# Performance work log

Hardware: AMD Instinct MI355X
Metric: run time of the kernel (lower is better)

The kernel has to match this reference:

```python
"""Two consecutive layers of a hybrid bidirectional trunk for a latent diffusion /
flow-matching generator with an un-noised context prefix.

Inputs:
  x      (BATCH, SEQ, D_MODEL)      noisy latent tokens (flattened grid, GRID_W columns)
  c      (BATCH, D_MODEL)           per-sample conditioning vector
  ctx    (BATCH, CTX_LEN, D_MODEL)  context tokens (plain sequence, no positions)
  c_ctx  (D_MODEL,)                 learned modulation vector used for context tokens
  all per-layer parameters are stacked on a leading DEPTH axis
Output:
  (BATCH, SEQ, D_MODEL) latent stream after DEPTH layers.

Each layer: half-step SwiGLU -> parallel gated token mixing (differential attention,
bidirectional Mamba-2 SSD, bidirectional S5) -> half-step SwiGLU. Every sub-layer is
adaLN-modulated (shift/scale/gate) and followed by a DeepNorm post-LayerNorm.
"""
import math
import jax
import jax.numpy as jnp
from jax import lax
import numpy as np

D_MODEL = 2048
BATCH = 4
SEQ = 4096
DEPTH = 2

GRID_W = 64
CTX_LEN = 256

DN_ALPHA = (2 * DEPTH) ** 0.25
DN_BETA = (8 * DEPTH) ** -0.25
N_SUB = 3
N_MOD = 3 * N_SUB
FFN_HALF = 0.5
D_FF = 5632
LN_EPS = 1e-5
RMS_EPS = 1e-6

BRANCH_W = D_MODEL // 2
N_BRANCH = 3

ATT_DH = 64
ATT_DV = 2 * ATT_DH
ATT_HEADS = BRANCH_W // ATT_DV
ATT_QK_W = ATT_HEADS * 2 * ATT_DH
ATT_BLOCK = 128
ROPE_BASE = 10000.0
ROPE_FREQS = ATT_DH // 4
LAMBDA_INIT_BASE = 0.8
LAMBDA_INIT_SPAN = 0.6
LAMBDA_INIT_RATE = 0.3

SSD_P = 64
SSD_HEADS = BRANCH_W // SSD_P
SSD_GROUPS = 4
SSD_HPG = SSD_HEADS // SSD_GROUPS
SSD_N = 128
SSD_CONV = 5
SSD_CHUNK = 128
SSD_INNER = SSD_HEADS * SSD_P
SSD_BC_W = SSD_GROUPS * SSD_N
SSD_XBC_W = SSD_INNER + 2 * SSD_BC_W
SSD_NORM_GROUP = SSD_INNER // SSD_GROUPS

S5_CH = BRANCH_W
S5_GROUP_CH = 16
S5_GROUPS = S5_CH // S5_GROUP_CH
S5_N = 64

IN_SPLITS = (ATT_QK_W, ATT_QK_W, ATT_HEADS * ATT_DV, SSD_INNER, SSD_XBC_W,
             2 * SSD_HEADS, S5_CH, N_BRANCH * D_MODEL)
IN_COLS = sum(IN_SPLITS)


def split_cols(t, sizes):
    cuts = [int(v) for v in np.cumsum(sizes)[:-1]]
    return jnp.split(t, cuts, axis=-1)


def flip_time(t, direction):
    return jnp.flip(t, axis=1) if direction else t


def layer_norm(t, g, b):
    tf = t.astype(jnp.float32)
    mu = jnp.mean(tf, axis=-1, keepdims=True)
    var = jnp.mean(jnp.square(tf - mu), axis=-1, keepdims=True)
    return ((tf - mu) * lax.rsqrt(var + LN_EPS) * g + b).astype(t.dtype)


def rms_norm(t, w):
    tf = t.astype(jnp.float32)
    return (tf * lax.rsqrt(jnp.mean(jnp.square(tf), axis=-1, keepdims=True) + RMS_EPS) * w).astype(t.dtype)


def swiglu(h, w1, w3, w2):
    return (jax.nn.silu(h @ w1) * (h @ w3)) @ w2


def adaln(m, j):
    return m[..., 3 * j, :], m[..., 3 * j + 1, :], m[..., 3 * j + 2, :]


def modulate(t, shift, scale):
    return t * (1.0 + scale) + shift


def post_norm(t, update, g, b):
    return layer_norm(DN_ALPHA * t + update, g, b)


def half_ffn(t, m, j, w1, w3, w2, g, b):
    shift, scale, gate = adaln(m, j)
    return post_norm(t, FFN_HALF * gate * swiglu(modulate(t, shift, scale), w1, w3, w2), g, b)


def axial_rope_tables(seq_len):
    rows = seq_len // GRID_W
    row = jnp.repeat(jnp.arange(rows), GRID_W)
    col = jnp.tile(jnp.arange(GRID_W), rows)
    inv = ROPE_BASE ** (-jnp.arange(ROPE_FREQS, dtype=jnp.float32) / ROPE_FREQS)
    ang = jnp.stack([row[:, None] * inv, col[:, None] * inv], axis=1)
    return jnp.cos(ang), jnp.sin(ang)


def apply_axial_rope(t, cos, sin):
    tr = t.astype(jnp.float32).reshape(*t.shape[:-1], 2, 2, ROPE_FREQS)
    t1, t2 = tr[..., 0, :], tr[..., 1, :]
    cs, sn = cos[:, None, None], sin[:, None, None]
    out = jnp.stack([t1 * cs - t2 * sn, t2 * cs + t1 * sn], axis=-2)
    return out.reshape(t.shape).astype(t.dtype)


def diff_attention(q, k, v, qc, kc, vc, lam_vec, subln_w, lam_init):
    bsz, seq = q.shape[:2]
    cos, sin = axial_rope_tables(seq)
    q = apply_axial_rope(q, cos, sin)
    k = apply_axial_rope(k, cos, sin)
    lv = lam_vec.astype(jnp.float32)
    lam = jnp.exp(jnp.sum(lv[0] * lv[1])) - jnp.exp(jnp.sum(lv[2] * lv[3])) + lam_init
    k_all = jnp.concatenate([kc, k], axis=1)
    v_all = jnp.concatenate([vc, v], axis=1)

    def attend(qb, kk, vv):
        s = jnp.einsum('bqhjd,bkhjd->bhjqk', qb, kk, preferred_element_type=jnp.float32) * (ATT_DH ** -0.5)
        p = jax.nn.softmax(s, axis=-1)
        a = p[:, :, 0] - lam * p[:, :, 1]
        return jnp.einsum('bhqk,bkhe->bqhe', a.astype(vv.dtype), vv)

    n_blk = seq // ATT_BLOCK
    q_blocks = q.reshape(bsz, n_blk, ATT_BLOCK, ATT_HEADS, 2, ATT_DH).swapaxes(0, 1)
    o = lax.map(lambda qb: attend(qb, k_all, v_all), q_blocks)
    o = o.swapaxes(0, 1).reshape(bsz, seq, ATT_HEADS, ATT_DV)
    oc = attend(qc, kc, vc)

    def heads_out(t):
        return (rms_norm(t, subln_w) * (1.0 - lam_init)).reshape(*t.shape[:2], ATT_HEADS * ATT_DV)

    return heads_out(o), heads_out(oc)


def dwconv_centred(u, w, b):
    out = lax.conv_general_dilated(
        u, w[:, None, :].astype(u.dtype), window_strides=(1,),
        padding=((SSD_CONV // 2, SSD_CONV // 2),),
        dimension_numbers=('NWC', 'WIO', 'NWC'), feature_group_count=u.shape[-1])
    return out + b.astype(u.dtype)


def ssd_chunked(xs, dt, a, bm, cm, h0):
    """xs (B,T,G,E,P), dt (B,T,G,E) f32, a (G,E), bm/cm (B,T,G,N), h0 (B,G,E,P,N).
    h_t = exp(dt_t a) h_{t-1} + dt_t B_t x_t ;  y_t = C_t h_t.  Returns y (B,T,G,E,P), h_T."""
    bsz, T, G, E, P = xs.shape
    N = bm.shape[-1]
    L = SSD_CHUNK
    nc = T // L
    f32 = jnp.float32
    xdt = (xs.astype(f32) * dt[..., None]).reshape(bsz, nc, L, G, E, P)
    bc = bm.astype(f32).reshape(bsz, nc, L, G, N)
    cc = cm.astype(f32).reshape(bsz, nc, L, G, N)
    da = (dt * a).reshape(bsz, nc, L, G, E).transpose(0, 1, 3, 4, 2)
    da_cs = jnp.cumsum(da, axis=-1)
    seg = da_cs[..., :, None] - da_cs[..., None, :]
    lower = jnp.tril(jnp.ones((L, L), dtype=bool))
    decay = jnp.where(lower, jnp.exp(jnp.where(lower, seg, 0.0)), 0.0)
    cb = jnp.einsum('bclgn,bcsgn->bcgls', cc, bc)
    y_diag = jnp.einsum('bcgels,bcsgep->bclgep', cb[:, :, :, None] * decay, xdt)
    to_end = jnp.exp(da_cs[..., -1:] - da_cs).transpose(0, 1, 4, 2, 3)
    states = jnp.einsum('bclgn,bclgep->bcgepn', bc, xdt * to_end[..., None])
    chunk_decay = jnp.exp(da_cs[..., -1])

    def carry_step(h, inp):
        dec, st = inp
        return h * dec[..., None, None] + st, h

    h_last, h_prev = lax.scan(carry_step, h0.astype(f32),
                              (chunk_decay.swapaxes(0, 1), states.swapaxes(0, 1)))
    h_prev = h_prev.swapaxes(0, 1)
    from_start = jnp.exp(da_cs).transpose(0, 1, 4, 2, 3)[..., None]
    y_off = jnp.einsum('bclgn,bcgepn->bclgep', cc, h_prev) * from_start
    return (y_diag + y_off).reshape(bsz, T, G, E, P), h_last


def mamba2_mixer(z, xbc, dt, zc, xbcc, dtc, conv_w, conv_b, a_log, dt_bias, d_skip, norm_w):
    f32 = jnp.float32
    a = -jnp.exp(a_log.astype(f32)).reshape(2, SSD_GROUPS, SSD_HPG)
    dsk = d_skip.astype(f32).reshape(SSD_GROUPS, SSD_HPG, 1)

    def prep(xbc_t, dt_t):
        bsz, T = xbc_t.shape[:2]
        xbc_t = jax.nn.silu(dwconv_centred(xbc_t, conv_w, conv_b))
        xs, bm, cm = split_cols(xbc_t, (SSD_INNER, SSD_BC_W, SSD_BC_W))
        xs = xs.reshape(bsz, T, SSD_GROUPS, SSD_HPG, SSD_P)
        bm = bm.reshape(bsz, T, SSD_GROUPS, SSD_N)
        cm = cm.reshape(bsz, T, SSD_GROUPS, SSD_N)
        dts = jax.nn.softplus(dt_t.astype(f32).reshape(bsz, T, 2, SSD_GROUPS, SSD_HPG)
                              + dt_bias.astype(f32).reshape(2, SSD_GROUPS, SSD_HPG))
        return xs, bm, cm, dts

    xs, bm, cm, dts = prep(xbc, dt)
    xsc, bmc, cmc, dtsc = prep(xbcc, dtc)
    y = xs.astype(f32) * dsk
    yc = xsc.astype(f32) * dsk
    h0 = jnp.zeros((xs.shape[0], SSD_GROUPS, SSD_HPG, SSD_P, SSD_N), f32)
    for direction in range(2):
        fl = lambda t: flip_time(t, direction)
        y_c, h_c = ssd_chunked(fl(xsc), fl(dtsc[:, :, direction]), a[direction], fl(bmc), fl(cmc), h0)
        y_l, _ = ssd_chunked(fl(xs), fl(dts[:, :, direction]), a[direction], fl(bm), fl(cm), h_c)
        yc = yc + fl(y_c)
        y = y + fl(y_l)

    def gate_norm(y_t, z_t):
        bsz, T = z_t.shape[:2]
        gated = y_t.reshape(bsz, T, SSD_INNER) * jax.nn.silu(z_t.astype(f32))
        normed = rms_norm(gated.reshape(bsz, T, SSD_GROUPS, SSD_NORM_GROUP),
                          norm_w.reshape(SSD_GROUPS, SSD_NORM_GROUP))
        return normed.reshape(bsz, T, SSD_INNER).astype(z_t.dtype)

    return gate_norm(y, z), gate_norm(yc, zc)


def complex_affine_combine(e1, e2):
    a1r, a1i, b1r, b1i = e1
    a2r, a2i, b2r, b2i = e2
    return (a1r * a2r - a1i * a2i, a1r * a2i + a1i * a2r,
            a2r * b1r - a2i * b1i + b2r, a2r * b1i + a2i * b1r + b2i)


def s5_scan(u, lam_re, lam_im, log_step, b_re, b_im, c_re, c_im, h0_re, h0_im):
    """u (B,T,G,16) f32; lam (G,N); log_step (G,); b (G,N,16); c (G,16,N); h0 (B,G,N).
    Returns Re(C h_t) (B,T,G,16) and the final complex state."""
    T = u.shape[1]
    step = jnp.exp(log_step)[:, None]
    mag = jnp.exp(lam_re * step)
    ang = lam_im * step
    ab_re, ab_im = mag * jnp.cos(ang), mag * jnp.sin(ang)
    den = lam_re * lam_re + lam_im * lam_im
    k_re = ((ab_re - 1.0) * lam_re + ab_im * lam_im) / den
    k_im = (ab_im * lam_re - (ab_re - 1.0) * lam_im) / den
    bb_re = k_re[..., None] * b_re - k_im[..., None] * b_im
    bb_im = k_re[..., None] * b_im + k_im[..., None] * b_re
    bu_re = jnp.einsum('btgh,gnh->btgn', u, bb_re)
    bu_im = jnp.einsum('btgh,gnh->btgn', u, bb_im)
    a_re = jnp.broadcast_to(ab_re, (1, T) + ab_re.shape)
    a_im = jnp.broadcast_to(ab_im, (1, T) + ab_im.shape)
    p_re, p_im, h_re, h_im = lax.associative_scan(
        complex_affine_combine, (a_re, a_im, bu_re, bu_im), axis=1)
    h_re, h_im = (h_re + p_re * h0_re[:, None] - p_im * h0_im[:, None],
                  h_im + p_re * h0_im[:, None] + p_im * h0_re[:, None])
    y = jnp.einsum('btgn,ghn->btgh', h_re, c_re) - jnp.einsum('btgn,ghn->btgh', h_im, c_im)
    return y, h_re[:, -1], h_im[:, -1]


def s5_mixer(u, uc, lam_re, lam_im, log_step, b_re, b_im, c_re, c_im, d_skip, glu_w, glu_b):
    f32 = jnp.float32
    grp = lambda t: t.astype(f32).reshape(*t.shape[:2], S5_GROUPS, S5_GROUP_CH)
    ug, ucg = grp(u), grp(uc)
    dsk = d_skip.astype(f32).reshape(S5_GROUPS, S5_GROUP_CH)
    y, yc = ug * dsk, ucg * dsk
    zeros = jnp.zeros((u.shape[0], S5_GROUPS, S5_N), f32)
    for direction in range(2):
        fl = lambda t: flip_time(t, direction)
        prm = [t[direction].astype(f32) for t in (lam_re, lam_im, log_step, b_re, b_im, c_re, c_im)]
        y_c, hc_re, hc_im = s5_scan(fl(ucg), *prm, zeros, zeros)
        y_l, _, _ = s5_scan(fl(ug), *prm, hc_re, hc_im)
        yc = yc + fl(y_c)
        y = y + fl(y_l)

    def glu(t):
        t = jax.nn.gelu(t.reshape(*t.shape[:2], S5_CH))
        return (t * jax.nn.sigmoid(t @ glu_w + glu_b)).astype(u.dtype)

    return glu(y), glu(yc)


def token_mixer(h, hc, w_in, att_lam, att_subln, lam_init, conv_w, conv_b, a_log, dt_bias,
                ssd_d, ssd_norm, lam_re, lam_im, log_step, b_re, b_im, c_re, c_im,
                s5_d, glu_w, glu_b, w_branch, w_out):
    q, k, v, z, xbc, dt, u, g = split_cols(h @ w_in, IN_SPLITS)
    qc, kc, vc, zc, xbcc, dtc, uc, gc = split_cols(hc @ w_in, IN_SPLITS)
    qk_heads = lambda t: t.reshape(*t.shape[:2], ATT_HEADS, 2, ATT_DH)
    v_heads = lambda t: t.reshape(*t.shape[:2], ATT_HEADS, ATT_DV)
    o_att, oc_att = diff_attention(qk_heads(q), qk_heads(k), v_heads(v),
                                   qk_heads(qc), qk_heads(kc), v_heads(vc),
                                   att_lam, att_subln, lam_init)
    o_ssd, oc_ssd = mamba2_mixer(z, xbc, dt, zc, xbcc, dtc, conv_w, conv_b, a_log, dt_bias, ssd_d, ssd_norm)
    o_s5, oc_s5 = s5_mixer(u, uc, lam_re, lam_im, log_step, b_re, b_im, c_re, c_im, s5_d, glu_w, glu_b)

    def merge(branches, gate_logits):
        br = jnp.stack([t.astype(gate_logits.dtype) for t in branches], axis=-2)
        gates = jax.nn.sigmoid(gate_logits.reshape(*gate_logits.shape[:-1], N_BRANCH, D_MODEL))
        mixed = jnp.sum(gates * jnp.einsum('btjc,jcd->btjd', br, w_branch), axis=-2)
        return mixed @ w_out

    return merge((o_att, o_ssd, o_s5), g), merge((oc_att, oc_ssd, oc_s5), gc)


def setup_inputs(seed: int = 0) -> dict:
    key = jax.random.key(seed)
    keys = jax.random.split(key, 40)
    kit = iter(range(40))
    f32 = jnp.float32
    L, D = DEPTH, D_MODEL

    def nrm(shape, scale):
        return jax.random.normal(keys[next(kit)], shape, f32) * scale

    def unif(shape, lo, hi):
        return jax.random.uniform(keys[next(kit)], shape, f32, lo, hi)

    x = nrm((BATCH, SEQ, D), 1.0)
    c = nrm((BATCH, D), 1.0)
    ctx = nrm((BATCH, CTX_LEN, D), 1.0)
    c_ctx = nrm((D,), 1.0)
    w_mod = nrm((L, D, N_MOD * D), D ** -0.5)
    b_mod = nrm((L, N_MOD * D), 0.01)
    ln_g = 1.0 + nrm((L, N_SUB, D), 0.02)
    ln_b = nrm((L, N_SUB, D), 0.02)
    ffn_w1 = nrm((L, 2, D, D_FF), D ** -0.5)
    ffn_w3 = nrm((L, 2, D, D_FF), D ** -0.5)
    ffn_w2 = nrm((L, 2, D_FF, D), DN_BETA * D_FF ** -0.5)
    w_in = nrm((L, D, IN_COLS), D ** -0.5)
    att_lam = nrm((L, 4, ATT_DH), 0.1)
    att_subln = 1.0 + nrm((L, ATT_DV), 0.02)
    ssd_conv_w = nrm((L, SSD_CONV, SSD_XBC_W), SSD_CONV ** -0.5)
    ssd_conv_b = nrm((L, SSD_XBC_W), 0.01)
    ssd_a_log = jnp.log(unif((L, 2, SSD_HEADS), 1.0, 16.0))
    dt0 = jnp.exp(unif((L, 2, SSD_HEADS), math.log(1e-3), math.log(1e-1)))
    ssd_dt_bias = dt0 + jnp.log(-jnp.expm1(-dt0))
    ssd_d = 1.0 + nrm((L, SSD_HEADS), 0.02)
    ssd_norm = 1.0 + nrm((L, SSD_INNER), 0.02)
    s5_lam_re = -0.5 * jnp.exp(nrm((L, 2, S5_GROUPS, S5_N), 0.02))
    s5_lam_im = math.pi * jnp.arange(S5_N, dtype=f32) + nrm((L, 2, S5_GROUPS, S5_N), 0.01)
    s5_log_step = unif((L, 2, S5_GROUPS), math.log(1e-3), math.log(1e-1))
    s5_b_re = nrm((L, 2, S5_GROUPS, S5_N, S5_GROUP_CH), (2 * S5_GROUP_CH) ** -0.5)
    s5_b_im = nrm((L, 2, S5_GROUPS, S5_N, S5_GROUP_CH), (2 * S5_GROUP_CH) ** -0.5)
    s5_c_re = nrm((L, 2, S5_GROUPS, S5_GROUP_CH, S5_N), S5_N ** -0.5)
    s5_c_im = nrm((L, 2, S5_GROUPS, S5_GROUP_CH, S5_N), S5_N ** -0.5)
    s5_d = nrm((L, S5_CH), 1.0)
    s5_glu_w = nrm((L, S5_CH, S5_CH), S5_CH ** -0.5)
    s5_glu_b = nrm((L, S5_CH), 0.01)
    w_branch = nrm((L, N_BRANCH, BRANCH_W, D), DN_BETA * BRANCH_W ** -0.5)
    w_out = nrm((L, D, D), DN_BETA * D ** -0.5)
    return {"x": x, "c": c, "ctx": ctx, "c_ctx": c_ctx, "w_mod": w_mod, "b_mod": b_mod,
            "ln_g": ln_g, "ln_b": ln_b, "ffn_w1": ffn_w1, "ffn_w3": ffn_w3, "ffn_w2": ffn_w2,
            "w_in": w_in, "att_lam": att_lam, "att_subln": att_subln,
            "ssd_conv_w": ssd_conv_w, "ssd_conv_b": ssd_conv_b, "ssd_a_log": ssd_a_log,
            "ssd_dt_bias": ssd_dt_bias, "ssd_d": ssd_d, "ssd_norm": ssd_norm,
            "s5_lam_re": s5_lam_re, "s5_lam_im": s5_lam_im, "s5_log_step": s5_log_step,
            "s5_b_re": s5_b_re, "s5_b_im": s5_b_im, "s5_c_re": s5_c_re, "s5_c_im": s5_c_im,
            "s5_d": s5_d, "s5_glu_w": s5_glu_w, "s5_glu_b": s5_glu_b,
            "w_branch": w_branch, "w_out": w_out}


def reference(x, c, ctx, c_ctx, w_mod, b_mod, ln_g, ln_b, ffn_w1, ffn_w3, ffn_w2, w_in,
              att_lam, att_subln, ssd_conv_w, ssd_conv_b, ssd_a_log, ssd_dt_bias, ssd_d, ssd_norm,
              s5_lam_re, s5_lam_im, s5_log_step, s5_b_re, s5_b_im, s5_c_re, s5_c_im,
              s5_d, s5_glu_w, s5_glu_b, w_branch, w_out):
    h, hc = x, ctx
    for i in range(DEPTH):
        mod = (jax.nn.silu(c) @ w_mod[i] + b_mod[i]).reshape(c.shape[0], 1, N_MOD, D_MODEL)
        mod_c = (jax.nn.silu(c_ctx) @ w_mod[i] + b_mod[i]).reshape(N_MOD, D_MODEL)
        lam_init = LAMBDA_INIT_BASE - LAMBDA_INIT_SPAN * math.exp(-LAMBDA_INIT_RATE * i)
        h = half_ffn(h, mod, 0, ffn_w1[i, 0], ffn_w3[i, 0], ffn_w2[i, 0], ln_g[i, 0], ln_b[i, 0])
        hc = half_ffn(hc, mod_c, 0, ffn_w1[i, 0], ffn_w3[i, 0], ffn_w2[i, 0], ln_g[i, 0], ln_b[i, 0])
        sh, sc, gt = adaln(mod, 1)
        shc, scc, gtc = adaln(mod_c, 1)
        y, yc = token_mixer(modulate(h, sh, sc), modulate(hc, shc, scc), w_in[i],
                            att_lam[i], att_subln[i], lam_init,
                            ssd_conv_w[i], ssd_conv_b[i], ssd_a_log[i], ssd_dt_bias[i], ssd_d[i], ssd_norm[i],
                            s5_lam_re[i], s5_lam_im[i], s5_log_step[i], s5_b_re[i], s5_b_im[i],
                            s5_c_re[i], s5_c_im[i], s5_d[i], s5_glu_w[i], s5_glu_b[i],
                            w_branch[i], w_out[i])
        h = post_norm(h, gt * y, ln_g[i, 1], ln_b[i, 1])
        h = half_ffn(h, mod, 2, ffn_w1[i, 1], ffn_w3[i, 1], ffn_w2[i, 1], ln_g[i, 2], ln_b[i, 2])
        if i + 1 < DEPTH:
            hc = post_norm(hc, gtc * yc, ln_g[i, 1], ln_b[i, 1])
            hc = half_ffn(hc, mod_c, 2, ffn_w1[i, 1], ffn_w3[i, 1], ffn_w2[i, 1], ln_g[i, 2], ln_b[i, 2])
    return h
```

## Files before the change

kernel.hip:

```cpp
#include <hip/hip_runtime.h>
#include <hip/hip_bf16.h>
#include <cstdio>
#include <cstdint>
#include <cmath>

#ifndef MK_PER_PHASE
#define MK_PER_PHASE 0
#endif

#define LAS __attribute__((address_space(3)))
#define GAS __attribute__((address_space(1)))
typedef unsigned short bf16_t;
typedef short bf16x8 __attribute__((ext_vector_type(8)));
typedef float f32x4 __attribute__((ext_vector_type(4)));
typedef float f32x2 __attribute__((ext_vector_type(2)));
typedef float f32x16 __attribute__((ext_vector_type(16)));
typedef unsigned u32x4 __attribute__((ext_vector_type(4)));
typedef unsigned u32x2 __attribute__((ext_vector_type(2)));
typedef short s16x4 __attribute__((ext_vector_type(4)));

constexpr int NB = 4, SEQ = 4096, CTX = 256, RB = SEQ + CTX  , R = NB * RB  , NPAN = R / 256  , PPB = RB / 256  ;
constexpr int D = 2048, DFF = 5632, N13 = 2 * DFF, NMOD = 9 * D  ;
constexpr int LDP = 13312;
constexpr int NIN = 13568;
constexpr int PQ = 0, PK = 1024, PV = 2048, PZ = 3072, PX = 4096, PU = 6144, PG = 7168;
constexpr float DN_ALPHA = 1.41421356237309515f;
constexpr float LN_EPS = 1e-5f, RMS_EPS = 1e-6f;
constexpr float QSCALE = 0.125f * 1.4426950408889634f;

constexpr size_t MiB = 1u << 20;
constexpr size_t WS_CTL = 0, CTL_ZERO_BYTES = 1 * MiB;
constexpr size_t WS_MOD = 1 * MiB;
constexpr size_t WS_ROPE = 2 * MiB;
constexpr size_t WS_STATS = 2 * MiB + 65536;
constexpr size_t WS_IDENT = 2 * MiB + 262144;
constexpr size_t WS_MODP = 3 * MiB;
constexpr size_t WS_DT = 15 * MiB;
constexpr size_t WS_H = 18 * MiB;
constexpr size_t WS_HM = 154 * MiB;
constexpr size_t WS_PROJ = 222 * MiB;
constexpr size_t WS_O = 664 * MiB;
constexpr size_t WS_YD = 732 * MiB;
constexpr size_t WS_YS = 800 * MiB;
constexpr size_t WS_W = 868 * MiB;
constexpr size_t W_13 = 0, W_2 = 88 * MiB, W_IN = 132 * MiB, W_B = 185 * MiB, W_O = 197 * MiB, W_GLU = 205 * MiB;
constexpr size_t WS_S5ST = 1075 * MiB;
constexpr size_t WS_S5H = 1143 * MiB;
constexpr size_t WS_S5M = 1183 * MiB;
constexpr size_t WS_S5A = 1207 * MiB;
constexpr size_t WS_END = 1208 * MiB;
constexpr int S5M = 1088;
constexpr int CW_BAR = 4096;

__device__ __forceinline__ unsigned cvt_pk_bf16(float lo, float hi) { unsigned r; asm volatile("v_cvt_pk_bf16_f32 %0, %1, %2" : "=v"(r) : "v"(lo), "v"(hi)); return r; }
__device__ __forceinline__ float bflo(unsigned u) { return __uint_as_float(u << 16); }
__device__ __forceinline__ float bfhi(unsigned u) { return __uint_as_float(u & 0xffff0000u); }
__device__ __forceinline__ float bf1(bf16_t h) { return __uint_as_float((unsigned)h << 16); }
__device__ __forceinline__ float sigmoidf_(float x) { return __builtin_amdgcn_rcpf(1.0f + __builtin_amdgcn_exp2f(-1.4426950408889634f * x)); }
__device__ __forceinline__ float siluf_(float x) { return x * sigmoidf_(x); }
__device__ __forceinline__ int lane_now() { int l; asm volatile("v_mbcnt_lo_u32_b32 %0, -1, 0\n\tv_mbcnt_hi_u32_b32 %0, -1, %0" : "=v"(l)); return l; }
__device__ __forceinline__ float shx(float v, int m, int lane) { return __int_as_float(__builtin_amdgcn_ds_bpermute((lane ^ m) << 2, __float_as_int(v))); }
__device__ __forceinline__ float wave_sum(float v, int lane) {
#pragma unroll
    for (int o = 1; o < 64; o <<= 1) v += shx(v, o, lane);
    return v;
}
#define LDS_WAIT() asm volatile("s_waitcnt lgkmcnt(0)" ::: "memory")
#define VM_WAIT() asm volatile("s_waitcnt vmcnt(0)" ::: "memory")

namespace pg8 {
constexpr int BM = 256, BK = 64, HALF = 128, HTB = HALF * BK * 2, STAGE_BYTES = 8 * HTB, NXCD = 8, WGM = 8, PPB_ = 17;
__host__ __device__ __forceinline__ int lds_byte(int r, int c) { const int st = (r >> 4) * 2 + (c >> 5), rr = r & 15, cc = c & 31, ob = rr * 64 + cc * 2; return st * 1024 + (ob ^ (((ob >> 9) & 1) << 5)); }
__host__ __device__ __forceinline__ void stage_rc(int b, int& R_, int& C_) { const int st = b / 1024, sb = b % 1024, swz = sb ^ (((sb >> 9) & 1) << 5); R_ = (st >> 1) * 16 + swz / 64; C_ = (st & 1) * 32 + (swz % 64) / 2; }

struct Unit { int pm, pn, aux, kt; const char* a; const char* b; };
struct Gemm { int lda, ldb, K; };

__device__ __forceinline__ void xcd_remap(int L, int nM, int nN, int& pm, int& pn) {
    const int nwg = nM * nN; int wgid = L;
    { const int q = nwg / NXCD, r = nwg % NXCD, xcd = wgid % NXCD, off = wgid / NXCD; wgid = (xcd < r ? xcd * (q + 1) : r * (q + 1) + (xcd - r) * q) + off; }
    const int nig = WGM * nN, gid = wgid / nig, fm = gid * WGM, gsz = (nM - fm) < WGM ? (nM - fm) : WGM;
    pm = fm + ((wgid % nig) % gsz); pn = (wgid % nig) / gsz;
}
struct StaticOrder {
    int nM, nN, nwg, G, c, kt, latonly, nctx; const char* A; const char* B; size_t tA, tB;
    __device__ __forceinline__ void init(int nM_, int nN_, int G_, int c_, const void* A_, int lda, const void* B_, int ldb, int K, int latonly_ = 0, int nctx_ = 0) { nM = nM_; nN = nN_; nwg = nM * nN; G = G_; c = c_; kt = K / BK; latonly = latonly_; nctx = nctx_;
        A = (const char*)A_; B = (const char*)B_; tA = (size_t)BM * lda * 2; tB = (size_t)BM * ldb * 2; }
    __device__ __forceinline__ bool next(int i, Unit& u) const {
        const long L = (long)i * G + c;
        if (L < nwg) { xcd_remap((int)L, nM, nN, u.pm, u.pn); if (latonly) u.pm += (u.pm >> 4) + 1; u.aux = 0; u.kt = kt; u.a = A + (size_t)u.pm * tA; u.b = B + (size_t)u.pn * tB; return true; }
        const int x = (int)(L - nwg); if (x >= nctx) return false;
        const int q = x & 3, t2 = x >> 2; u.pm = PPB_ * (t2 / nN); u.pn = t2 % nN; u.aux = 1; u.kt = kt >> 2;
        u.a = A + (size_t)u.pm * tA + (size_t)q * (kt >> 2) * BK * 2; u.b = B + (size_t)u.pn * tB + (size_t)q * (kt >> 2) * BK * 2; return true;
    }
};
template <class Epi, class Sched, int AMODE = 0, bool HOOK = false>
__device__ __forceinline__ void gemm_phase(LAS unsigned char* lds, const Gemm g, const Sched& S, const Epi& E, const int tid) {
    const int wid = __builtin_amdgcn_readfirstlane(tid >> 6), lane = tid & 63, wr = wid >> 2, wc = wid & 3, fr = lane & 15, fq = lane >> 4;
    unsigned voffA[2], voffB[2];
#pragma unroll
    for (int i = 0; i < 2; ++i) { int R_, C_; stage_rc(tid * 16 + i * 8192, R_, C_);
        voffA[i] = (AMODE == 1) ? (unsigned)((R_ * 16 + (C_ >> 4)) * LDP + (C_ & 15)) * 2u : (unsigned)(R_ * g.lda + C_) * 2u; voffB[i] = (unsigned)(R_ * g.ldb + C_) * 2u; }
    const size_t kstep = (size_t)(BK * 2), kstepA = (AMODE == 1) ? (size_t)(4 * LDP * 2) : kstep;
    const size_t hstepA = (AMODE == 1) ? (size_t)HALF * 16 * LDP * 2 : (size_t)HALF * g.lda * 2, hstepB = (size_t)HALF * g.ldb * 2;
    const unsigned ldsw = (unsigned)wid * 1024u;
    const int aoff = lds_byte(wr * 64 + fr, fq * 8), boff = lds_byte(wc * 32 + fr, fq * 8);
#define PG8_SA(b, h) (((b) * 2 + (h)) * HTB)
#define PG8_SB(b, h) ((4 + (b) * 2 + (h)) * HTB)
#define PG8_STAGE(bufoff, gbase, voff) do { _Pragma("unroll") for (int _i = 0; _i < 2; ++_i) \
        __builtin_amdgcn_global_load_lds((const unsigned*)((const char*)(gbase) + (voff)[_i]), (LAS unsigned*)(lds + (bufoff) + ldsw + _i * 8192), 16, 0, 0); } while (0)
#define PG8_LDA(dst, b, h) do { _Pragma("unroll") for (int m = 0; m < 4; ++m) _Pragma("unroll") for (int k = 0; k < 2; ++k) dst[m][k] = *(const LAS bf16x8*)(lds + PG8_SA(b, h) + aoff + m * 2048 + k * 1024); } while (0)
#define PG8_LDB(dst, b, h) do { _Pragma("unroll") for (int n = 0; n < 2; ++n) _Pragma("unroll") for (int k = 0; k < 2; ++k) dst[n][k] = *(const LAS bf16x8*)(lds + PG8_SB(b, h) + boff + n * 2048 + k * 1024); } while (0)
#define PG8_MMA(ai, bj, At, Bt) do { __builtin_amdgcn_s_setprio(1); _Pragma("unroll") for (int m = 0; m < 4; ++m) _Pragma("unroll") for (int n = 0; n < 2; ++n) _Pragma("unroll") for (int k = 0; k < 2; ++k) \
        acc[ai][bj][m][n] = __builtin_amdgcn_mfma_f32_16x16x32_bf16(Bt[n][k], At[m][k], acc[ai][bj][m][n], 0, 0, 0); __builtin_amdgcn_s_setprio(0); } while (0)
#define PG8_WAIT_V(n) asm volatile("s_waitcnt vmcnt(" #n ")" ::: "memory")
#define PG8_WAIT_L(n) asm volatile("s_waitcnt lgkmcnt(" #n ")" ::: "memory")
#define PG8_BAR __builtin_amdgcn_s_barrier()
#define PG8_SCHED __builtin_amdgcn_sched_barrier(0)
    Unit cur, nxt; int ui = 0;
    if (!S.next(0, cur)) return;
    f32x4 acc[2][2][4][2];
#pragma unroll
    for (int a = 0; a < 2; ++a)
#pragma unroll
        for (int b = 0; b < 2; ++b)
#pragma unroll
            for (int m = 0; m < 4; ++m)
#pragma unroll
                for (int n = 0; n < 2; ++n) acc[a][b][m][n] = (f32x4){0.f, 0.f, 0.f, 0.f};
    bf16x8 At[4][2], B0[2][2], B1[2][2];
    const char* cA = cur.a; const char* cB = cur.b;
    PG8_STAGE(PG8_SB(0, 0), cB, voffB); PG8_STAGE(PG8_SB(0, 1), cB + hstepB, voffB); PG8_STAGE(PG8_SA(0, 0), cA, voffA); PG8_STAGE(PG8_SA(0, 1), cA + hstepA, voffA);
    if (wr == 1) PG8_BAR;
    PG8_WAIT_V(2); PG8_BAR;
    PG8_STAGE(PG8_SB(1, 0), cB + kstep, voffB); PG8_STAGE(PG8_SA(1, 0), cA + kstepA, voffA); PG8_STAGE(PG8_SB(1, 1), cB + hstepB + kstep, voffB);
    PG8_WAIT_V(6); PG8_BAR;
    for (;;) {
        const bool has_next = S.next(ui + 1, nxt);
        const char* nA = has_next ? nxt.a : cA; const char* nB = has_next ? nxt.b : cB;
        const int nt = cur.kt;
        for (int t = 0; t < nt; t += 2) {
            const bool last = (t == nt - 2);
            if constexpr (HOOK) { if (t == 16 || t == 32) E.mid(acc, cur, t >> 4, wr, wc); }
            const char* a1 = cA + (size_t)(t + 1) * kstepA;
            const char* a2 = last ? nA : cA + (size_t)(t + 2) * kstepA; const char* b2 = last ? nB : cB + (size_t)(t + 2) * kstep;
            const char* a3 = a2 + kstepA; const char* b3 = b2 + kstep;
            PG8_LDB(B0, 0, 0); PG8_LDB(B1, 0, 1); PG8_SCHED; PG8_LDA(At, 0, 0); PG8_STAGE(PG8_SA(1, 1), a1 + hstepA, voffA);
            PG8_WAIT_V(8); PG8_WAIT_L(0); PG8_BAR; PG8_MMA(0, 0, At, B0); PG8_MMA(0, 1, At, B1); PG8_BAR; PG8_SCHED;
            PG8_LDA(At, 0, 1); PG8_STAGE(PG8_SB(0, 0), b2, voffB); PG8_STAGE(PG8_SB(0, 1), b2 + hstepB, voffB); PG8_STAGE(PG8_SA(0, 0), a2, voffA);
            PG8_WAIT_V(8); PG8_WAIT_L(0); PG8_BAR; PG8_MMA(1, 0, At, B0); PG8_MMA(1, 1, At, B1); PG8_BAR; PG8_SCHED;
            PG8_LDB(B0, 1, 0); PG8_LDB(B1, 1, 1); PG8_SCHED; PG8_LDA(At, 1, 0); PG8_STAGE(PG8_SA(0, 1), a2 + hstepA, voffA);
            PG8_WAIT_V(8); PG8_WAIT_L(0); PG8_BAR; PG8_MMA(0, 0, At, B0); PG8_MMA(0, 1, At, B1); PG8_BAR; PG8_SCHED;
            PG8_LDA(At, 1, 1); PG8_STAGE(PG8_SB(1, 0), b3, voffB); PG8_STAGE(PG8_SB(1, 1), b3 + hstepB, voffB); PG8_STAGE(PG8_SA(1, 0), a3, voffA);
            PG8_WAIT_V(8); PG8_WAIT_L(0); PG8_BAR; PG8_MMA(1, 0, At, B0); PG8_MMA(1, 1, At, B1); PG8_BAR; PG8_SCHED;
        }
        if (wr == 0) PG8_BAR;
        E(acc, cur, wr, wc, fr, fq);
        if (!has_next) break;
#pragma unroll
        for (int a = 0; a < 2; ++a)
#pragma unroll
            for (int b = 0; b < 2; ++b)
#pragma unroll
                for (int m = 0; m < 4; ++m)
#pragma unroll
                    for (int n = 0; n < 2; ++n) acc[a][b][m][n] = (f32x4){0.f, 0.f, 0.f, 0.f};
        cur = nxt; cA = nA; cB = nB; ++ui;
        if (wr == 1) PG8_BAR;
    }
    PG8_WAIT_V(0);
    PG8_BAR;
#undef PG8_SA
#undef PG8_SB
#undef PG8_STAGE
#undef PG8_LDA
#undef PG8_LDB
#undef PG8_MMA
#undef PG8_WAIT_V
#undef PG8_WAIT_L
#undef PG8_BAR
#undef PG8_SCHED
}
}

struct EpiSwiGLU {
    bf16_t* O;
    __device__ __forceinline__ void operator()(const f32x4 (&acc)[2][2][4][2], const pg8::Unit& u, int wr, int wc, int, int) const { const int ln_ = lane_now(); const int fr = ln_ & 15, fq = ln_ >> 4;
        const int row0 = u.pm * 256 + wr * 64 + fr, hc0 = u.pn * 128 + wc * 16 + 4 * fq;
#pragma unroll
        for (int ai = 0; ai < 2; ++ai)
#pragma unroll
            for (int m = 0; m < 4; ++m) { bf16_t* rowp = O + (size_t)(row0 + ai * 128 + m * 16) * DFF + hc0;
#pragma unroll
                for (int bj = 0; bj < 2; ++bj) { const f32x4 a = acc[ai][bj][m][0], b = acc[ai][bj][m][1];
                    u32x2 w; w.x = cvt_pk_bf16(siluf_(a[0]) * b[0], siluf_(a[1]) * b[1]); w.y = cvt_pk_bf16(siluf_(a[2]) * b[2], siluf_(a[3]) * b[3]);
                    *(u32x2*)(rowp + bj * 64) = w; } }
    }
};
struct EpiResid {
    float* H; const float* gate; const float* lng; const float* lnb; const float* xsrc;
    __device__ __forceinline__ void operator()(const f32x4 (&acc)[2][2][4][2], const pg8::Unit& u, int wr, int wc, int, int) const { const int ln_ = lane_now(); const int fr = ln_ & 15, fq = ln_ >> 4;
        const int pp = u.pm % PPB, mi = (pp == 0) ? 4 : (u.pm / PPB);
        const int row0 = u.pm * 256 + wr * 64 + fr, col0 = u.pn * 256 + wc * 32 + 4 * fq;
        if (u.aux) {
#pragma unroll
            for (int bj = 0; bj < 2; ++bj)
#pragma unroll
                for (int n = 0; n < 2; ++n) { const f32x4 gv = *(const f32x4*)(gate + (size_t)mi * NMOD + col0 + bj * 128 + n * 16);
#pragma unroll
                    for (int ai = 0; ai < 2; ++ai)
#pragma unroll
                        for (int m = 0; m < 4; ++m) { float* p = H + (size_t)(row0 + ai * 128 + m * 16) * D + col0 + bj * 128 + n * 16; const f32x4 v = gv * acc[ai][bj][m][n];
                            unsafeAtomicAdd(p, v[0]); unsafeAtomicAdd(p + 1, v[1]); unsafeAtomicAdd(p + 2, v[2]); unsafeAtomicAdd(p + 3, v[3]); } }
            return;
        }
        const float* tsrc = xsrc ? xsrc + (size_t)((u.pm / PPB) * 16 + (pp - 1)) * 256 * D : H + (size_t)u.pm * 256 * D;
#pragma unroll
        for (int bj = 0; bj < 2; ++bj)
#pragma unroll
            for (int n = 0; n < 2; ++n) { const int c = col0 + bj * 128 + n * 16; const f32x4 gv = *(const f32x4*)(gate + (size_t)mi * NMOD + c);
                const f32x4 g4 = *(const f32x4*)(lng + c) * DN_ALPHA, b4 = *(const f32x4*)(lnb + c) * DN_ALPHA;
#pragma unroll
                for (int ai = 0; ai < 2; ++ai)
#pragma unroll
                    for (int m = 0; m < 4; ++m) { const size_t row = (size_t)(row0 + ai * 128 + m * 16); float* p = H + row * D + c; const f32x4 t = *(const f32x4*)(tsrc + (row - (size_t)u.pm * 256) * D + c);
                        const f32x2 st = *(const f32x2*)((const float*)((const char*)H - WS_H + WS_STATS) + row * 2);
                        *(f32x4*)p = (t - st.x) * st.y * g4 + b4 + gv * acc[ai][bj][m][n]; } }
    }
};
struct EpiProj {
    bf16_t* P; float* DT; const float* rc; const float* rs;
    __device__ __forceinline__ void operator()(const f32x4 (&acc)[2][2][4][2], const pg8::Unit& u, int wr, int wc, int, int) const { const int ln_ = lane_now(); const int fr = ln_ & 15, fq = ln_ >> 4;
        const int pp = u.pm % PPB; const int row0 = u.pm * 256 + wr * 64 + fr;
        const int pn = u.pn;
        if (pn == 52) {
            if (wc == 0) {
#pragma unroll
                for (int ai = 0; ai < 2; ++ai)
#pragma unroll
                    for (int m = 0; m < 4; ++m)
#pragma unroll
                        for (int n = 0; n < 2; ++n) *(f32x4*)(DT + (size_t)(row0 + ai * 128 + m * 16) * 32 + n * 16 + 4 * fq) = acc[ai][0][m][n];
            }
            return;
        }
        const int col0 = pn * 256 + wc * 32 + 4 * fq;
        const int mode = (pn < 8) ? ((pp != 0) ? 1 : 0) : ((pn >= 12 && pn < 16) ? 2 : (pn >= 28 ? 3 : 0));
        const float sc = (pn < 4) ? QSCALE : 1.0f;
#pragma unroll
        for (int ai = 0; ai < 2; ++ai)
#pragma unroll
            for (int m = 0; m < 4; ++m) { const int rl = ai * 128 + wr * 64 + m * 16 + fr; bf16_t* rowp = P + (size_t)(u.pm * 256 + rl) * LDP + col0;
                f32x4 cs = (f32x4){1.f, 1.f, 1.f, 1.f}, sn = (f32x4){0.f, 0.f, 0.f, 0.f};
                if (mode == 1) { const int t = (pp - 1) * 256 + rl; const int pos = (wc & 1) ? (t & 63) : (t >> 6); cs = *(const f32x4*)(rc + pos * 16 + 4 * fq); sn = *(const f32x4*)(rs + pos * 16 + 4 * fq); }
#pragma unroll
                for (int bj = 0; bj < 2; ++bj) { f32x4 v0 = acc[ai][bj][m][0], v1 = acc[ai][bj][m][1];
                    if (mode == 1) { const f32x4 o0 = v0 * cs - v1 * sn, o1 = v1 * cs + v0 * sn; v0 = o0; v1 = o1; }
                    else if (mode == 2) {
#pragma unroll
                        for (int e = 0; e < 4; ++e) { v0[e] = siluf_(v0[e]); v1[e] = siluf_(v1[e]); } }
                    else if (mode == 3) {
#pragma unroll
                        for (int e = 0; e < 4; ++e) { v0[e] = sigmoidf_(v0[e]); v1[e] = sigmoidf_(v1[e]); } }
                    v0 = v0 * sc; v1 = v1 * sc;
                    u32x2 w0, w1; w0.x = cvt_pk_bf16(v0[0], v0[1]); w0.y = cvt_pk_bf16(v0[2], v0[3]); w1.x = cvt_pk_bf16(v1[0], v1[1]); w1.y = cvt_pk_bf16(v1[2], v1[3]);
                    *(u32x2*)(rowp + bj * 128) = w0; *(u32x2*)(rowp + bj * 128 + 16) = w1; } }
    }
};
struct EpiGlu {
    bf16_t* P; const float* bias;
    __device__ __forceinline__ void operator()(const f32x4 (&acc)[2][2][4][2], const pg8::Unit& u, int wr, int wc, int, int) const { const int ln_ = lane_now(); const int fr = ln_ & 15, fq = ln_ >> 4;
        const int row0 = u.pm * 256 + wr * 64 + fr, col0 = u.pn * 256 + wc * 32 + 4 * fq;
#pragma unroll
        for (int ai = 0; ai < 2; ++ai)
#pragma unroll
            for (int m = 0; m < 4; ++m) { bf16_t* rowp = P + (size_t)(row0 + ai * 128 + m * 16) * LDP;
#pragma unroll
                for (int bj = 0; bj < 2; ++bj)
#pragma unroll
                    for (int n = 0; n < 2; ++n) { const int c = col0 + bj * 128 + n * 16; const f32x4 bv = *(const f32x4*)(bias + c); const u32x2 tv = *(const u32x2*)(rowp + PU + c);
                        const f32x4 a = acc[ai][bj][m][n] + bv; u32x2 w;
                        w.x = cvt_pk_bf16(bflo(tv.x) * sigmoidf_(a[0]), bfhi(tv.x) * sigmoidf_(a[1])); w.y = cvt_pk_bf16(bflo(tv.y) * sigmoidf_(a[2]), bfhi(tv.y) * sigmoidf_(a[3]));
                        *(u32x2*)(rowp + PK + c) = w; } }
    }
};
struct EpiMerge {
    const bf16_t* P; bf16_t* MIXB;
    static __device__ __forceinline__ int goff(int seg) { return PG + (seg == 0 ? 0 : (seg == 1 ? 4096 : 2048)); }
    __device__ __forceinline__ void mid(f32x4 (&acc)[2][2][4][2], const pg8::Unit& u, int seg, int wr, int wc) const {
        const int ln_ = lane_now(); const int fr = ln_ & 15, fq = ln_ >> 4;
        const int row0 = u.pm * 256 + wr * 64 + fr, col0 = u.pn * 256 + wc * 32 + 4 * fq; const int gp = goff(seg - 1), gn = goff(seg);
#pragma unroll
        for (int ai = 0; ai < 2; ++ai) {
            u32x2 a[4][2][2], b[4][2][2];
#pragma unroll
            for (int m = 0; m < 4; ++m) { const bf16_t* rp = P + (size_t)(row0 + ai * 128 + m * 16) * LDP + col0;
#pragma unroll
                for (int bj = 0; bj < 2; ++bj)
#pragma unroll
                    for (int n = 0; n < 2; ++n) { a[m][bj][n] = *(const u32x2*)(rp + gp + bj * 128 + n * 16); b[m][bj][n] = *(const u32x2*)(rp + gn + bj * 128 + n * 16); } }
            asm volatile("s_waitcnt vmcnt(0)" ::: "memory");
#pragma unroll
            for (int m = 0; m < 4; ++m)
#pragma unroll
                for (int bj = 0; bj < 2; ++bj)
#pragma unroll
                    for (int n = 0; n < 2; ++n) { f32x4 r;
                        r[0] = bflo(a[m][bj][n].x) * __builtin_amdgcn_rcpf(fmaxf(bflo(b[m][bj][n].x), 1e-30f)); r[1] = bfhi(a[m][bj][n].x) * __builtin_amdgcn_rcpf(fmaxf(bfhi(b[m][bj][n].x), 1e-30f));
                        r[2] = bflo(a[m][bj][n].y) * __builtin_amdgcn_rcpf(fmaxf(bflo(b[m][bj][n].y), 1e-30f)); r[3] = bfhi(a[m][bj][n].y) * __builtin_amdgcn_rcpf(fmaxf(bfhi(b[m][bj][n].y), 1e-30f));
                        acc[ai][bj][m][n] = acc[ai][bj][m][n] * r; }
            asm volatile("" ::: "memory"); }
    }
    __device__ __forceinline__ void operator()(const f32x4 (&acc)[2][2][4][2], const pg8::Unit& u, int wr, int wc, int, int) const { const int ln_ = lane_now(); const int fr = ln_ & 15, fq = ln_ >> 4;
        const int row0 = u.pm * 256 + wr * 64 + fr, col0 = u.pn * 256 + wc * 32 + 4 * fq; const int gl = goff(2);
#pragma unroll
        for (int ai = 0; ai < 2; ++ai)
#pragma unroll
            for (int m = 0; m < 4; ++m) { const size_t row = (size_t)(row0 + ai * 128 + m * 16);
#pragma unroll
                for (int bj = 0; bj < 2; ++bj)
#pragma unroll
                    for (int n = 0; n < 2; ++n) { const int c = col0 + bj * 128 + n * 16; const u32x2 gv = *(const u32x2*)(P + row * LDP + gl + c);
                        f32x4 v = acc[ai][bj][m][n]; v[0] *= fmaxf(bflo(gv.x), 1e-30f); v[1] *= fmaxf(bfhi(gv.x), 1e-30f); v[2] *= fmaxf(bflo(gv.y), 1e-30f); v[3] *= fmaxf(bfhi(gv.y), 1e-30f);
                        u32x2 w; w.x = cvt_pk_bf16(v[0], v[1]); w.y = cvt_pk_bf16(v[2], v[3]); *(u32x2*)(MIXB + row * D + c) = w; } }
    }
};

struct S5AOrder {
    int G, c; const char* A; const char* B;
    __device__ __forceinline__ bool next(int i, pg8::Unit& u) const {
        const int idx = i * G + c; if (idx >= 640) return false;
        const int g = idx / 10, r = idx - 10 * g, nt = r / 5, mt = r - 5 * nt;
        u.pm = mt; u.pn = nt; u.aux = g; u.kt = 4; u.a = A + (size_t)(16 * g) * 2 + (size_t)mt * 256 * 16 * LDP * 2; u.b = B + (size_t)(g * 512 + nt * 256) * 256 * 2; return true;
    }
};
struct EpiS5A {
    bf16_t* YL; float* ST;
    __device__ __forceinline__ void operator()(const f32x4 (&acc)[2][2][4][2], const pg8::Unit& u, int wr, int wc, int, int) const { const int ln_ = lane_now(); const int fr = ln_ & 15, fq = ln_ >> 4;
        const int g = u.aux;
#pragma unroll
        for (int ai = 0; ai < 2; ++ai)
#pragma unroll
            for (int m = 0; m < 4; ++m) { const int mr = u.pm * 256 + ai * 128 + wr * 64 + m * 16 + fr; if (mr < S5M) {
#pragma unroll
                for (int bj = 0; bj < 2; ++bj)
#pragma unroll
                    for (int n = 0; n < 2; ++n) { const f32x4 v = acc[ai][bj][m][n];
                        if (u.pn == 0) { const int rho = 8 * bj + 2 * wc + n; u32x2 w; w.x = cvt_pk_bf16(v[0], v[1]); w.y = cvt_pk_bf16(v[2], v[3]); *(u32x2*)(YL + (size_t)(16 * mr + rho) * 1024 + 16 * g + 4 * fq) = w; }
                        else *(f32x4*)(ST + ((size_t)g * S5M + mr) * 256 + bj * 128 + wc * 32 + n * 16 + 4 * fq) = v; } } }
    }
};
struct S5COrder {
    int G, c; const char* A; const char* B;
    __device__ __forceinline__ bool next(int i, pg8::Unit& u) const {
        const int idx = i * G + c; if (idx >= 320) return false;
        const int g = idx / 5, mt = idx - 5 * g;
        u.pm = mt; u.pn = 0; u.aux = g; u.kt = 4; u.a = A + ((size_t)g * 1280 + mt * 256) * 256 * 2; u.b = B + (size_t)g * 256 * 256 * 2; return true;
    }
};
struct EpiS5C {
    const bf16_t* YL; bf16_t* P;
    __device__ __forceinline__ void operator()(const f32x4 (&acc)[2][2][4][2], const pg8::Unit& u, int wr, int wc, int, int) const { const int ln_ = lane_now(); const int fr = ln_ & 15, fq = ln_ >> 4;
        const int g = u.aux;
#pragma unroll
        for (int ai = 0; ai < 2; ++ai)
#pragma unroll
            for (int m = 0; m < 4; ++m) { const int mr = u.pm * 256 + ai * 128 + wr * 64 + m * 16 + fr; if (mr < S5M) {
#pragma unroll
                for (int bj = 0; bj < 2; ++bj)
#pragma unroll
                    for (int n = 0; n < 2; ++n) { const int rho = 8 * bj + 2 * wc + n; const size_t row = (size_t)(16 * mr + rho);
                        const u32x2 yl = *(const u32x2*)(YL + row * 1024 + 16 * g + 4 * fq); f32x4 v = acc[ai][bj][m][n];
                        v[0] += bflo(yl.x); v[1] += bfhi(yl.x); v[2] += bflo(yl.y); v[3] += bfhi(yl.y);
#pragma unroll
                        for (int e = 0; e < 4; ++e) { const float x = v[e]; const float inner = 0.7978845608028654f * (x + 0.044715f * x * x * x); const float th = 1.0f - 2.0f * __builtin_amdgcn_rcpf(1.0f + __builtin_amdgcn_exp2f(2.8853900817779268f * inner)); v[e] = 0.5f * x * (1.0f + th); }
                        u32x2 w; w.x = cvt_pk_bf16(v[0], v[1]); w.y = cvt_pk_bf16(v[2], v[3]); *(u32x2*)(P + row * LDP + PU + 16 * g + 4 * fq) = w; } } }
    }
};

namespace attn_body {
using bf16 = __hip_bfloat16;
constexpr int NW = 8, QBLK = 32, KVBLK = 64;
constexpr int PQKV = LDP, PO = 1024;
__device__ __forceinline__ int crow(int r, int hi) { return (r & 3) + 8 * (r >> 2) + 4 * hi; }
#define SBAR() __builtin_amdgcn_sched_barrier(0)
constexpr int NSLOT = 3, SLOTB = 8192;
constexpr int LDS_K = 0, LDS_V = NSLOT * SLOTB, LDS_WS = 2 * NSLOT * SLOTB, LDS_OST = LDS_WS + NW * 64 * 4, LDS_BYTES = LDS_OST + NW * 4096;
__device__ __forceinline__ void glds16(const void* gsrc, unsigned lds_dst) { unsigned keep;
  asm volatile("s_mov_b32 %0, m0\n\ts_mov_b32 m0, %2\n\ts_nop 0\n\tglobal_load_lds_dwordx4 %1, off\n\ts_mov_b32 m0, %0" : "=&s"(keep) : "v"(gsrc), "s"(lds_dst) : "memory"); }
__device__ __forceinline__ float max3f(float a, float b, float c) { float r; asm("v_max3_f32 %0, %1, %2, %3" : "=v"(r) : "v"(a), "v"(b), "v"(c)); return r; }
__device__ __forceinline__ float max2f(float a, float b) { float r; asm("v_max_f32_e32 %0, %1, %2" : "=v"(r) : "v"(a), "v"(b)); return r; }
__device__ __forceinline__ float fadd_s(float a, float b) { float r; asm("v_add_f32_e32 %0, %1, %2" : "=v"(r) : "v"(a), "v"(b)); return r; }
__device__ __forceinline__ float fsub_s(float a, float b) { float r; asm("v_sub_f32_e32 %0, %1, %2" : "=v"(r) : "v"(a), "v"(b)); return r; }
typedef float f32x2_t __attribute__((ext_vector_type(2))); typedef __bf16 bf16x2_t __attribute__((ext_vector_type(2)));
__device__ __forceinline__ unsigned cvtpk_s(float lo, float hi) { f32x2_t v = {lo, hi}; bf16x2_t b = __builtin_convertvector(v, bf16x2_t); return __builtin_bit_cast(unsigned, b); }
#define WAIT_BAR(N) asm volatile("s_waitcnt vmcnt(" #N ") lgkmcnt(0)\n\ts_barrier" ::: "memory")
__device__ __forceinline__ void qkt(f32x16& p0, f32x16& p1, const char* Kslot, const bf16x8* qr, const f32x16& negm, int r32, int hi) {
  const char* kb = Kslot + hi * 1024 + r32 * 16;
#pragma unroll
  for (int d0 = 0; d0 < 4; ++d0) {
    const bf16x8 b0 = *reinterpret_cast<const bf16x8*>(kb + d0 * 2048);
    const bf16x8 b1 = *reinterpret_cast<const bf16x8*>(kb + d0 * 2048 + 512);
    if (d0 == 0) { p0 = __builtin_amdgcn_mfma_f32_32x32x16_bf16(b0, qr[0], negm, 0, 0, 0); p1 = __builtin_amdgcn_mfma_f32_32x32x16_bf16(b1, qr[0], negm, 0, 0, 0); }
    else { p0 = __builtin_amdgcn_mfma_f32_32x32x16_bf16(b0, qr[d0], p0, 0, 0, 0); p1 = __builtin_amdgcn_mfma_f32_32x32x16_bf16(b1, qr[d0], p1, 0, 0, 0); } }
}
typedef __attribute__((address_space(3))) const char* lds_cptr;
typedef short v4i16_t __attribute__((ext_vector_type(4)));
__device__ __forceinline__ void kload8(bf16x8* kf, lds_cptr kp) {
  kf[0] = *(const __attribute__((address_space(3))) bf16x8*)(kp);        kf[1] = *(const __attribute__((address_space(3))) bf16x8*)(kp + 512);
  kf[2] = *(const __attribute__((address_space(3))) bf16x8*)(kp + 2048); kf[3] = *(const __attribute__((address_space(3))) bf16x8*)(kp + 2560);
  kf[4] = *(const __attribute__((address_space(3))) bf16x8*)(kp + 4096); kf[5] = *(const __attribute__((address_space(3))) bf16x8*)(kp + 4608);
  kf[6] = *(const __attribute__((address_space(3))) bf16x8*)(kp + 6144); kf[7] = *(const __attribute__((address_space(3))) bf16x8*)(kp + 6656);
}
__device__ __forceinline__ void kload2(bf16x8* kf, lds_cptr kp, int j) { kf[2 * j] = *(const __attribute__((address_space(3))) bf16x8*)(kp + j * 2048); kf[2 * j + 1] = *(const __attribute__((address_space(3))) bf16x8*)(kp + j * 2048 + 512); }
__device__ __forceinline__ s16x4 vtr(lds_cptr p) { return __builtin_bit_cast(s16x4, __builtin_amdgcn_ds_read_tr16_b64_v4i16((__attribute__((address_space(3))) v4i16_t*)p)); }
__device__ __forceinline__ float rowmax(const f32x16& p0, const f32x16& p1) {
  float a = max3f(p0[0], p0[1], p1[0]), b = max3f(p0[2], p0[3], p1[1]); a = max3f(a, p1[2], p1[3]);
#pragma unroll
  for (int r = 4; r < 16; r += 4) { a = max3f(a, p0[r], p0[r + 1]); b = max3f(b, p0[r + 2], p0[r + 3]); a = max3f(a, p1[r], p1[r + 1]); b = max3f(b, p1[r + 2], p1[r + 3]); }
  const float m = max2f(a, b);
  auto rr = __builtin_amdgcn_permlane32_swap(__float_as_uint(m), __float_as_uint(m), false, false);
  return max2f(__uint_as_float(rr[0]), __uint_as_float(rr[1]));
}
__device__ __forceinline__ void pv(f32x16* o, int vb, bf16x8 pa0, bf16x8 pa1, bf16x8 pa2, bf16x8 pa3) {
#pragma unroll
  for (int d0 = 0; d0 < 2; ++d0) { s16x4 lo[4], hi[4];
#pragma unroll
    for (int ks = 0; ks < 4; ++ks) {
      asm volatile("ds_read_b64_tr_b16 %0,%1 offset:%c2" : "=&v"(lo[ks]) : "v"(vb), "i"(d0 * 4096 + ks * 1024) : "memory");
      asm volatile("ds_read_b64_tr_b16 %0,%1 offset:%c2" : "=&v"(hi[ks]) : "v"(vb), "i"(d0 * 4096 + ks * 1024 + 512) : "memory"); }
    asm volatile("s_waitcnt lgkmcnt(0)" ::: "memory"); SBAR();
#define PK(k) (bf16x8){lo[k][0], lo[k][1], lo[k][2], lo[k][3], hi[k][0], hi[k][1], hi[k][2], hi[k][3]}
    o[d0] = __builtin_amdgcn_mfma_f32_32x32x16_bf16(pa0, PK(0), o[d0], 0, 0, 0);
    o[d0] = __builtin_amdgcn_mfma_f32_32x32x16_bf16(pa1, PK(1), o[d0], 0, 0, 0);
    o[d0] = __builtin_amdgcn_mfma_f32_32x32x16_bf16(pa2, PK(2), o[d0], 0, 0, 0);
    o[d0] = __builtin_amdgcn_mfma_f32_32x32x16_bf16(pa3, PK(3), o[d0], 0, 0, 0);
#undef PK
  }
}
template <int THRL> __device__ __forceinline__ void attn_unit(const bf16* Q0, const bf16* __restrict__ Kh, const bf16* __restrict__ Vh, bf16* O0, const int NT, char* shm, const int tid) {
  const int lane = tid & 63, r32 = lane & 31, hi = lane >> 5; const int wid = __builtin_amdgcn_readfirstlane(tid >> 6);
  const bf16* Qw = Q0 + (long)(wid * QBLK) * PQKV;
  const unsigned lds0 = (unsigned)(uintptr_t)shm;
  float* wsf = (float*)(shm + LDS_WS) + wid * 64;
  const bf16* ksrc = Kh + (long)lane * PQKV + wid * 8;
  const bf16* vsrc = Vh + (long)(16 * (wid & 3) + (lane >> 2)) * PQKV + (wid >> 2) * 32 + (lane & 3) * 8;
  const unsigned kdst = lds0 + LDS_K + wid * 1024, vdst = lds0 + LDS_V + wid * 1024;
#define DMA_K(t, slot) glds16(ksrc + (long)(t) * KVBLK * PQKV, (unsigned)__builtin_amdgcn_readfirstlane(kdst + (slot)))
#define DMA_V(t, slot) glds16(vsrc + (long)(t) * KVBLK * PQKV, (unsigned)__builtin_amdgcn_readfirstlane(vdst + (slot)))
  const int vb0 = (int)(lds0 + LDS_V) + ((lane >> 4) & 1) * 32 + (lane & 3) * 8 + (4 * hi + ((lane & 15) >> 2)) * 64;
  const char* Kbase = shm + LDS_K; bf16x8 kf[8];
  const lds_cptr shm3 = (lds_cptr)shm; const lds_cptr kp0 = shm3 + LDS_K + hi * 1024 + r32 * 16; const lds_cptr vp0 = shm3 + LDS_V + ((lane >> 4) & 1) * 32 + (lane & 3) * 8 + (4 * hi + ((lane & 15) >> 2)) * 64;
  DMA_K(0, 0); DMA_V(0, 0); DMA_K(1, SLOTB);
  bf16x8 qr[4];
#pragma unroll
  for (int d0 = 0; d0 < 4; ++d0) qr[d0] = *reinterpret_cast<const bf16x8*>(&Qw[(long)r32 * PQKV + d0 * 16 + hi * 8]);
  float zf_; asm volatile("v_mov_b32 %0, 0" : "=v"(zf_)); float mhat = 0.f, l_reg = 0.f; f32x16 o[2], negm;
  _Pragma("unroll") for (int r = 0; r < 16; ++r) { o[0][r] = zf_; o[1][r] = zf_; negm[r] = zf_; } asm volatile("" : "+v"(negm));
  bool resc = false;
#define START(P0, P1) do { const float rm = rowmax(P0, P1); resc = false; \
    { const float dl = rm; mhat = fadd_s(mhat, dl); \
      _Pragma("unroll") for (int r = 0; r < 16; ++r) { P0[r] = fsub_s(P0[r], dl); P1[r] = fsub_s(P1[r], dl); } \
      _Pragma("unroll") for (int r = 0; r < 16; ++r) negm[r] = -mhat; asm volatile("" : "+v"(negm)); } \
    _Pragma("unroll") for (int r = 0; r < 16; ++r) P0[r] = __builtin_amdgcn_exp2f(P0[r]); } while (0)
#define RESC() do { if (resc) { asm volatile("s_waitcnt lgkmcnt(0)" ::: "memory"); \
      _Pragma("unroll") for (int d_ = 0; d_ < 2; ++d_) _Pragma("unroll") for (int r = 0; r < 16; ++r) o[d_][r] *= wsf[crow(r, hi)]; } } while (0)
  f32x16 pA0, pA1, pB0, pB1;
  int sl_prev = 0, sl_cur = 0, sl_next = SLOTB;
#define ROT() do { sl_prev = sl_cur; sl_cur = sl_next; sl_next = (sl_next == (NSLOT - 1) * SLOTB) ? 0 : sl_next + SLOTB; } while (0)
  DMA_K(2, 2 * SLOTB);
  WAIT_BAR(3);
  qkt(pA0, pA1, Kbase, qr, negm, r32, hi); asm volatile("s_nop 15\n\ts_nop 7" : "+v"(pA0), "+v"(pA1));
  START(pA0, pA1);
  _Pragma("unroll") for (int r = 0; r < 16; ++r) pA1[r] = __builtin_amdgcn_exp2f(pA1[r]);
  WAIT_BAR(0);
  DMA_K(3, 0); DMA_V(1, SLOTB);
  ROT();
  kload8(kf, kp0 + sl_cur);
  WAIT_BAR(2);
  s16x4 vlo[8], vhi[8]; u32x4 pw0, pw1, pw2, pw3;
#define PKW(P, B) cvtpk_s(P[B], P[B + 1])
#define PAF(k) __builtin_bit_cast(bf16x8, pw##k)
#define VFR(i) (bf16x8){vlo[i][0], vlo[i][1], vlo[i][2], vlo[i][3], vhi[i][0], vhi[i][1], vhi[i][2], vhi[i][3]}
#define PIN(x) asm volatile("" : "+v"(x))
#define MX3(a, b, c) __builtin_fmaxf(__builtin_fmaxf((a), (b)), (c))
#define GAPA(MF, A0, A1, A2, A3, W0, W1, PW) do { MF; sacc += A0; sacc += A1; sacc += A2; sacc += A3; PIN(sacc); W0; W1; PIN(PW); SBAR(); } while (0)
#define EX(v) __builtin_amdgcn_exp2f(v)
#define GAPB(MF, X, B) do { MF; X[B] = EX(X[B]); X[B + 1] = EX(X[B + 1]); X[B + 2] = EX(X[B + 2]); X[B + 3] = EX(X[B + 3]); PIN(X); SBAR(); } while (0)
#define VRD(i) do { vlo[i] = vtr(vp_ + (((i) >> 2) * 4096 + ((i) & 3) * 1024)); vhi[i] = vtr(vp_ + (((i) >> 2) * 4096 + ((i) & 3) * 1024 + 512)); } while (0)
#define KRD(G, j) do { if (G) { kload2(kf, kp0 + sl_next, j); SBAR(); } } while (0)
#define STEP(C0, C1, P0, P1, t, GK, GV, GL) do { SBAR(); \
    const lds_cptr vp_ = vp0 + sl_prev; \
    VRD(0); SBAR(); float sacc = (P0[0] + P0[1]); \
    GAPA(C0 = __builtin_amdgcn_mfma_f32_32x32x16_bf16(kf[0], qr[0], negm, 0, 0, 0), P0[2], P0[3], P0[4], P0[5],     pw0[0] = PKW(P0, 0), pw0[1] = PKW(P0, 2), pw0); \
    VRD(4); SBAR(); GAPA(C1 = __builtin_amdgcn_mfma_f32_32x32x16_bf16(kf[1], qr[0], negm, 0, 0, 0), P0[6], P0[7], P0[8], P0[9],     pw0[2] = PKW(P0, 4), pw0[3] = PKW(P0, 6), pw0); \
    VRD(1); SBAR(); GAPA(C0 = __builtin_amdgcn_mfma_f32_32x32x16_bf16(kf[2], qr[1], C0, 0, 0, 0),   P0[10], P0[11], P0[12], P0[13], pw1[0] = PKW(P0, 8), pw1[1] = PKW(P0, 10), pw1); \
    VRD(5); SBAR(); GAPA(C1 = __builtin_amdgcn_mfma_f32_32x32x16_bf16(kf[3], qr[1], C1, 0, 0, 0),   P0[14], P0[15], P1[0], P1[1],   pw1[2] = PKW(P0, 12), pw1[3] = PKW(P0, 14), pw1); \
    VRD(2); SBAR(); GAPA(C0 = __builtin_amdgcn_mfma_f32_32x32x16_bf16(kf[4], qr[2], C0, 0, 0, 0),   P1[2], P1[3], P1[4], P1[5],     pw2[0] = PKW(P1, 0), pw2[1] = PKW(P1, 2), pw2); \
    VRD(6); SBAR(); GAPA(C1 = __builtin_amdgcn_mfma_f32_32x32x16_bf16(kf[5], qr[2], C1, 0, 0, 0),   P1[6], P1[7], P1[8], P1[9],     pw2[2] = PKW(P1, 4), pw2[3] = PKW(P1, 6), pw2); \
    VRD(3); SBAR(); GAPA(C0 = __builtin_amdgcn_mfma_f32_32x32x16_bf16(kf[6], qr[3], C0, 0, 0, 0),   P1[10], P1[11], P1[12], P1[13], pw3[0] = PKW(P1, 8), pw3[1] = PKW(P1, 10), pw3); \
    VRD(7); SBAR(); GAPA(C1 = __builtin_amdgcn_mfma_f32_32x32x16_bf16(kf[7], qr[3], C1, 0, 0, 0),   P1[14], P1[15], 0.f, 0.f,       pw3[2] = PKW(P1, 12), pw3[3] = PKW(P1, 14), pw3); \
    l_reg += sacc; \
    if (GK) { DMA_K((t) + 3, sl_cur); } if (GV) { DMA_V((t) + 1, sl_next); } \
    { float a = MX3(C0[0], C0[1], C1[0]), b = MX3(C0[2], C0[3], C1[1]); a = MX3(a, C1[2], C1[3]); \
      _Pragma("unroll") for (int r = 4; r < 16; r += 4) { a = MX3(a, C0[r], C0[r + 1]); b = MX3(b, C0[r + 2], C0[r + 3]); a = MX3(a, C1[r], C1[r + 1]); b = MX3(b, C1[r + 2], C1[r + 3]); } \
      float rm = __builtin_fmaxf(a, b); { auto rr = __builtin_amdgcn_permlane32_swap(__float_as_uint(rm), __float_as_uint(rm), false, false); rm = __builtin_fmaxf(__uint_as_float(rr[0]), __uint_as_float(rr[1])); } \
      resc = false; \
      if (__builtin_expect(__any(rm > (float)THRL), 0)) { const float dl = __builtin_fmaxf(rm, 0.f); mhat += dl; \
        _Pragma("unroll") for (int r = 0; r < 16; ++r) { C0[r] -= dl; C1[r] -= dl; } \
        _Pragma("unroll") for (int r = 0; r < 16; ++r) negm[r] = -mhat; asm volatile("" : "+v"(negm)); \
        const float f = __builtin_amdgcn_exp2f(-dl); l_reg *= f; if (hi == 0) wsf[r32] = f; resc = true; } } \
    SBAR(); \
    GAPB(o[0] = __builtin_amdgcn_mfma_f32_32x32x16_bf16(PAF(0), VFR(0), o[0], 0, 0, 0), C0, 0); \
    GAPB(o[1] = __builtin_amdgcn_mfma_f32_32x32x16_bf16(PAF(0), VFR(4), o[1], 0, 0, 0), C0, 4); \
    KRD(GL, 0); GAPB(o[0] = __builtin_amdgcn_mfma_f32_32x32x16_bf16(PAF(1), VFR(1), o[0], 0, 0, 0), C0, 8); \
    KRD(GL, 1); GAPB(o[1] = __builtin_amdgcn_mfma_f32_32x32x16_bf16(PAF(1), VFR(5), o[1], 0, 0, 0), C0, 12); \
    KRD(GL, 2); GAPB(o[0] = __builtin_amdgcn_mfma_f32_32x32x16_bf16(PAF(2), VFR(2), o[0], 0, 0, 0), C1, 0); \
    KRD(GL, 3); GAPB(o[1] = __builtin_amdgcn_mfma_f32_32x32x16_bf16(PAF(2), VFR(6), o[1], 0, 0, 0), C1, 4); \
    GAPB(o[0] = __builtin_amdgcn_mfma_f32_32x32x16_bf16(PAF(3), VFR(3), o[0], 0, 0, 0), C1, 8); \
    GAPB(o[1] = __builtin_amdgcn_mfma_f32_32x32x16_bf16(PAF(3), VFR(7), o[1], 0, 0, 0), C1, 12); \
    } while (0)
  int t = 1;
  for (; t + 5 < NT; t += 2) {
    STEP(pB0, pB1, pA0, pA1, t, true, true, true);     WAIT_BAR(2); RESC(); ROT();
    STEP(pA0, pA1, pB0, pB1, t + 1, true, true, true); WAIT_BAR(2); RESC(); ROT();
  }
#define ENDW(tt) do { if ((tt) + 3 < NT) { WAIT_BAR(2); } else if ((tt) + 2 < NT) { WAIT_BAR(1); } else { WAIT_BAR(0); } } while (0)
  for (; t + 1 < NT; t += 2) {
    STEP(pB0, pB1, pA0, pA1, t, (t + 3 < NT), (t + 1 < NT), (t + 1 < NT));         ENDW(t);     RESC(); ROT();
    STEP(pA0, pA1, pB0, pB1, t + 1, (t + 4 < NT), (t + 2 < NT), (t + 2 < NT));     ENDW(t + 1); RESC(); ROT();
  }
  STEP(pB0, pB1, pA0, pA1, NT - 1, false, false, false); RESC();
  { float sacc = pB0[0] + pB0[1]; _Pragma("unroll") for (int r = 2; r < 16; ++r) sacc += pB0[r]; _Pragma("unroll") for (int r = 0; r < 16; ++r) sacc += pB1[r]; l_reg += sacc;
    pw0 = (u32x4){PKW(pB0, 0), PKW(pB0, 2), PKW(pB0, 4), PKW(pB0, 6)}; pw1 = (u32x4){PKW(pB0, 8), PKW(pB0, 10), PKW(pB0, 12), PKW(pB0, 14)}; pw2 = (u32x4){PKW(pB1, 0), PKW(pB1, 2), PKW(pB1, 4), PKW(pB1, 6)}; pw3 = (u32x4){PKW(pB1, 8), PKW(pB1, 10), PKW(pB1, 12), PKW(pB1, 14)};
    SBAR(); pv(o, vb0 + sl_cur, PAF(0), PAF(1), PAF(2), PAF(3)); }
#undef PKW
#undef PAF
#undef VFR
#undef PIN
#undef MX3
#undef GAPA
#undef GAPB
#undef EX
#undef VRD
#undef KRD
#undef STEP
#undef ENDW
  { auto rr = __builtin_amdgcn_permlane32_swap(__float_as_uint(l_reg), __float_as_uint(l_reg), false, false); l_reg = __uint_as_float(rr[0]) + __uint_as_float(rr[1]); }
  if (hi == 0) wsf[32 + r32] = l_reg; asm volatile("s_waitcnt lgkmcnt(0)" ::: "memory");
  float rli[16];
#pragma unroll
  for (int r = 0; r < 16; ++r) rli[r] = __builtin_amdgcn_rcpf(wsf[32 + crow(r, hi)]);
  bf16* Ow = O0 + (long)(wid * QBLK) * PO;
  { bf16* stg = (bf16*)(shm + LDS_OST) + wid * 2048;
#pragma unroll
    for (int r = 0; r < 16; ++r) { const int orow = crow(r, hi);
#pragma unroll
      for (int d0 = 0; d0 < 2; ++d0) stg[orow * 64 + d0 * 32 + r32] = __float2bfloat16(o[d0][r] * rli[r]); }
    asm volatile("s_waitcnt lgkmcnt(0)" ::: "memory");
#pragma unroll
    for (int i = 0; i < 4; ++i) { const int row = i * 8 + (lane >> 3), ch = lane & 7; const u32x4 v = *(const u32x4*)(stg + row * 64 + ch * 8); *(u32x4*)(Ow + (long)row * PO + ch * 8) = v; } }
  asm volatile("s_waitcnt lgkmcnt(0)\n\ts_barrier" ::: "memory");
#undef DMA_K
#undef DMA_V
#undef START
#undef RESC
#undef ROT
}
#undef SBAR
#undef WAIT_BAR
}


namespace attn128 {
using bf16 = __hip_bfloat16;
constexpr int NW = 8, QBLK = 32, KVBLK = 64, LDQ = LDP, LDK = LDP, LDO = 1024;
constexpr size_t SHM_V = KVBLK * 128 * 2, SHM_K = KVBLK * 64 * 2, SHM_ATTN = 2 * SHM_V + 2 * SHM_K + NW * 64 * 4;
constexpr float THRL = 11.5f;
#define A128_KSWZ(row, colB) ((row) * 128 + ((colB) ^ (((row) & 7) << 4)))
#define A128_SBAR() __builtin_amdgcn_sched_barrier(0)
__device__ __forceinline__ int crow(int r, int hi) { return (r & 3) + 8 * (r >> 2) + 4 * hi; }
__device__ __forceinline__ void partialSM(f32x16& p0, f32x16& p1, float& m_reg, float& mn, float& alpha) {
  float pmax = p0[0];
#pragma unroll
  for (int r = 1; r < 16; ++r) pmax = fmaxf(pmax, p0[r]);
#pragma unroll
  for (int r = 0; r < 16; ++r) pmax = fmaxf(pmax, p1[r]);
  { auto rr = __builtin_amdgcn_permlane32_swap(__float_as_uint(pmax), __float_as_uint(pmax), false, false); pmax = fmaxf(__uint_as_float(rr[0]), __uint_as_float(rr[1])); }
  if (__builtin_expect(__all(pmax - m_reg <= THRL), 1)) { mn = m_reg; alpha = 1.f; }
  else { mn = fmaxf(m_reg, pmax); alpha = __builtin_amdgcn_exp2f(m_reg - mn); m_reg = mn; }
#pragma unroll
  for (int r = 0; r < 16; ++r) { p0[r] = p0[r] - mn; p1[r] = p1[r] - mn; }
#pragma unroll
  for (int r = 0; r < 16; ++r) p0[r] = __builtin_amdgcn_exp2f(p0[r]);
}
__device__ __forceinline__ void finishSM(f32x16& p0, f32x16& p1, float alpha, float& l_reg, bf16x8& pa0, bf16x8& pa1, bf16x8& pa2, bf16x8& pa3) {
#pragma unroll
  for (int r = 0; r < 16; ++r) p1[r] = __builtin_amdgcn_exp2f(p1[r]);
  float ps = 0;
#pragma unroll
  for (int r = 0; r < 16; ++r) ps += p0[r];
#pragma unroll
  for (int r = 0; r < 16; ++r) ps += p1[r];
  { auto rr = __builtin_amdgcn_permlane32_swap(__float_as_uint(ps), __float_as_uint(ps), false, false); ps = __uint_as_float(rr[0]) + __uint_as_float(rr[1]); }
  l_reg = l_reg * alpha + ps;
#define A128_PK4(P, BASE, OUT) do { unsigned a0 = cvt_pk_bf16(P[BASE + 0], P[BASE + 1]), a1 = cvt_pk_bf16(P[BASE + 2], P[BASE + 3]);   \
    unsigned b0 = cvt_pk_bf16(P[BASE + 4], P[BASE + 5]), b1 = cvt_pk_bf16(P[BASE + 6], P[BASE + 7]);                              \
    auto r0 = __builtin_amdgcn_permlane32_swap(a0, b0, false, false); auto r1 = __builtin_amdgcn_permlane32_swap(a1, b1, false, false); \
    u32x4 w = {r0[0], r1[0], r0[1], r1[1]}; OUT = __builtin_bit_cast(bf16x8, w); } while (0)
  A128_PK4(p0, 0, pa0); A128_PK4(p0, 8, pa1); A128_PK4(p1, 0, pa2); A128_PK4(p1, 8, pa3);
#undef A128_PK4
}
__device__ __forceinline__ void qkt(f32x16& p0, f32x16& p1, const char* Ks, const bf16x8* qr, int r32, int hi) {
#pragma unroll
  for (int i = 0; i < 16; ++i) { p0[i] = 0.f; p1[i] = 0.f; }
#pragma unroll
  for (int d0 = 0; d0 < 4; ++d0) { const int cb = (d0 * 16 + hi * 8) * 2;
    const bf16x8 b0 = *reinterpret_cast<const bf16x8*>(Ks + A128_KSWZ(r32, cb));
    const bf16x8 b1 = *reinterpret_cast<const bf16x8*>(Ks + A128_KSWZ(32 + r32, cb));
    p0 = __builtin_amdgcn_mfma_f32_32x32x16_bf16(b0, qr[d0], p0, 0, 0, 0);
    p1 = __builtin_amdgcn_mfma_f32_32x32x16_bf16(b1, qr[d0], p1, 0, 0, 0); }
}
__device__ __forceinline__ int v_st(int k, int c) { const int kk = (k & ~0xC) | ((k & 4) << 1) | ((k & 8) >> 1); return ((kk >> 3) * 4 + (c >> 5)) * 512 + ((kk & 7) * 32 + (c & 31)) * 2; }
__device__ __forceinline__ int v_rd_base(int lane) { return ((lane & 3) << 3) | (((lane >> 2) & 3) << 6) | (((lane >> 4) & 1) << 5) | (((lane >> 5) & 1) << 8); }
constexpr int v_rd_off(int d0, int ks, int half) { return d0 * 512 + ks * 4096 + half * 2048; }
template <int OFF> __device__ __forceinline__ s16x4 tr_read(int vb) { s16x4 r; asm volatile("ds_read_b64_tr_b16 %0, %1 offset:%2" : "=&v"(r) : "v"(vb), "i"(OFF) : "memory"); return r; }
template <int D0> __device__ __forceinline__ void pv_one(f32x16& od, int vb, bf16x8 pa0, bf16x8 pa1, bf16x8 pa2, bf16x8 pa3) {
  const s16x4 l0 = tr_read<v_rd_off(D0, 0, 0)>(vb), h0 = tr_read<v_rd_off(D0, 0, 1)>(vb), l1 = tr_read<v_rd_off(D0, 1, 0)>(vb), h1 = tr_read<v_rd_off(D0, 1, 1)>(vb);
  const s16x4 l2 = tr_read<v_rd_off(D0, 2, 0)>(vb), h2 = tr_read<v_rd_off(D0, 2, 1)>(vb), l3 = tr_read<v_rd_off(D0, 3, 0)>(vb), h3 = tr_read<v_rd_off(D0, 3, 1)>(vb);
  asm volatile("s_waitcnt lgkmcnt(0)" ::: "memory"); A128_SBAR();
#define A128_PK(L, H) (bf16x8){L[0], L[1], L[2], L[3], H[0], H[1], H[2], H[3]}
  od = __builtin_amdgcn_mfma_f32_32x32x16_bf16(pa0, A128_PK(l0, h0), od, 0, 0, 0);
  od = __builtin_amdgcn_mfma_f32_32x32x16_bf16(pa1, A128_PK(l1, h1), od, 0, 0, 0);
  od = __builtin_amdgcn_mfma_f32_32x32x16_bf16(pa2, A128_PK(l2, h2), od, 0, 0, 0);
  od = __builtin_amdgcn_mfma_f32_32x32x16_bf16(pa3, A128_PK(l3, h3), od, 0, 0, 0);
#undef A128_PK
}
__device__ __forceinline__ void pv_d0(f32x16* o, int vb, bf16x8 pa0, bf16x8 pa1, bf16x8 pa2, bf16x8 pa3) {
  pv_one<0>(o[0], vb, pa0, pa1, pa2, pa3); pv_one<1>(o[1], vb, pa0, pa1, pa2, pa3); pv_one<2>(o[2], vb, pa0, pa1, pa2, pa3); pv_one<3>(o[3], vb, pa0, pa1, pa2, pa3);
}
__device__ __forceinline__ void unit(const bf16* __restrict__ Qb, const bf16* __restrict__ Kh, const bf16* __restrict__ Vh, bf16_t* __restrict__ Ob, int seq, char* lds, const int tid) {
  const int wid = __builtin_amdgcn_readfirstlane(tid >> 6), lane = tid & 63, r32 = lane & 31, hi = lane >> 5;
  char* V_lds = lds; char* K_lds = lds + 2 * SHM_V;
  float* ws = (float*)(lds + 2 * SHM_V + 2 * SHM_K) + wid * 64; float* li_l = ws; float* al_l = ws + 32;
  float m_reg = -1e30f, l_reg = 0; f32x16 o[4]; bf16x8 qr[4];
#pragma unroll
  for (int d = 0; d < 4; ++d)
#pragma unroll
    for (int r = 0; r < 16; ++r) o[d][r] = 0.f;
  const bf16* Qw = Qb + (long)(wid * QBLK + r32) * LDQ + hi * 8;
#pragma unroll
  for (int d0 = 0; d0 < 4; ++d0) qr[d0] = *reinterpret_cast<const bf16x8*>(Qw + d0 * 16);
  const int sr = tid >> 4, sc = (tid & 15) * 8, vst0 = v_st(sr, sc), vst1 = v_st(32 + sr, sc);
  const int kr = tid >> 3, kc = (tid & 7) * 8, kst = A128_KSWZ(kr, kc * 2);
  const int vb0 = (int)(uintptr_t)V_lds + v_rd_base(lane);
  struct { bf16x8 vs0, vs1, ks0; } sr_[2];
#define A128_SLOAD(i, k0) do { sr_[i].vs0 = *reinterpret_cast<const bf16x8*>(&Vh[(long)((k0) + sr) * LDK + sc]); sr_[i].vs1 = *reinterpret_cast<const bf16x8*>(&Vh[(long)((k0) + 32 + sr) * LDK + sc]); \
    sr_[i].ks0 = *reinterpret_cast<const bf16x8*>(&Kh[(long)((k0) + kr) * LDK + kc]); } while (0)
#define A128_SWRITE(b, i) do { *(bf16x8*)(V_lds + (b) * SHM_V + vst0) = sr_[i].vs0; *(bf16x8*)(V_lds + (b) * SHM_V + vst1) = sr_[i].vs1; *(bf16x8*)(K_lds + (b) * SHM_K + kst) = sr_[i].ks0; } while (0)
#define A128_SWAIT() asm volatile("s_waitcnt vmcnt(3)" ::: "memory")
#define A128_RESC(a) do { if (__any((a) < 1.f)) { if (hi == 0) al_l[r32] = (a); asm volatile("s_waitcnt lgkmcnt(0)" ::: "memory"); \
    _Pragma("unroll") for (int d = 0; d < 4; ++d) _Pragma("unroll") for (int r = 0; r < 16; ++r) o[d][r] *= al_l[crow(r, hi)]; } } while (0)
  f32x16 pA0, pA1, pB0, pB1; float mnA, mnB, alA, alB; bf16x8 pa0, pa1, pa2, pa3; const int NT = seq / KVBLK;
  A128_SLOAD(0, 0); asm volatile("s_waitcnt vmcnt(0)" ::: "memory"); A128_SWRITE(0, 0); __syncthreads();
  qkt(pA0, pA1, K_lds, qr, r32, hi); partialSM(pA0, pA1, m_reg, mnA, alA);
  A128_SLOAD(1, KVBLK); if (2 < NT) A128_SLOAD(0, 2 * KVBLK);
  A128_SWAIT(); A128_SWRITE(1, 1); __syncthreads();
  for (int j = 1; j + 1 < NT; j += 2) {
    A128_SBAR(); qkt(pB0, pB1, K_lds + SHM_K, qr, r32, hi);
    finishSM(pA0, pA1, alA, l_reg, pa0, pa1, pa2, pa3); A128_SBAR();
    A128_SLOAD(1, (j + 2) * KVBLK); A128_SBAR();
    pv_d0(o, vb0, pa0, pa1, pa2, pa3); partialSM(pB0, pB1, m_reg, mnB, alB);
    __syncthreads(); A128_SWAIT(); A128_SWRITE(0, 0);
    A128_RESC(alB); __syncthreads();
    A128_SBAR(); qkt(pA0, pA1, K_lds, qr, r32, hi);
    finishSM(pB0, pB1, alB, l_reg, pa0, pa1, pa2, pa3); A128_SBAR();
    if (j + 3 < NT) A128_SLOAD(0, (j + 3) * KVBLK); A128_SBAR();
    pv_d0(o, vb0 + (int)SHM_V, pa0, pa1, pa2, pa3); partialSM(pA0, pA1, m_reg, mnA, alA);
    __syncthreads(); A128_SWAIT(); A128_SWRITE(1, 1);
    A128_RESC(alA); __syncthreads();
  }
  A128_SBAR(); qkt(pB0, pB1, K_lds + SHM_K, qr, r32, hi);
  finishSM(pA0, pA1, alA, l_reg, pa0, pa1, pa2, pa3); A128_SBAR();
  pv_d0(o, vb0, pa0, pa1, pa2, pa3); partialSM(pB0, pB1, m_reg, mnB, alB);
  __syncthreads(); A128_RESC(alB);
  finishSM(pB0, pB1, alB, l_reg, pa0, pa1, pa2, pa3); A128_SBAR();
  pv_d0(o, vb0 + (int)SHM_V, pa0, pa1, pa2, pa3);
  if (hi == 0) li_l[r32] = l_reg; asm volatile("s_waitcnt lgkmcnt(0)" ::: "memory");
  float rli[16];
#pragma unroll
  for (int r = 0; r < 16; ++r) rli[r] = __builtin_amdgcn_rcpf(li_l[crow(r, hi)]);
  bf16_t* Ow = Ob + (long)(wid * QBLK) * LDO;
#pragma unroll
  for (int r = 0; r < 16; ++r) { const int orow = crow(r, hi);
#pragma unroll
    for (int d0 = 0; d0 < 4; ++d0) Ow[(long)orow * LDO + d0 * 32 + r32] = (bf16_t)(cvt_pk_bf16(o[d0][r] * rli[r], 0.f) & 0xffffu); }
  __syncthreads();
#undef A128_SLOAD
#undef A128_SWRITE
#undef A128_SWAIT
#undef A128_RESC
}
#undef A128_KSWZ
#undef A128_SBAR
}

#define XB_TMO      128
#define XB_XCNT(j)  (256  + 64 * (j))
#define XB_XSUB(j)  (1280 + 64 * (j))
#define XB_XGEN(j)  (2304 + 64 * (j))
#define XB_TOP      3328
#define XB_TOPGEN   3392
#define XCD_BAR_WORDS 3456
#define XB_SPIN_CAP (1u << 18)
__device__ __forceinline__ unsigned xb_ld(unsigned* p)              { return __hip_atomic_load(p, __ATOMIC_RELAXED, __HIP_MEMORY_SCOPE_AGENT); }
__device__ __forceinline__ unsigned xb_add(unsigned* p, unsigned v) { return __hip_atomic_fetch_add(p, v, __ATOMIC_RELAXED, __HIP_MEMORY_SCOPE_AGENT); }
__device__ __forceinline__ unsigned xb_xcc_id() { return (unsigned)__builtin_amdgcn_s_getreg((3 << 11) | 20) & 0xFu; }
#define XB_SPIN(cond, bar) do { unsigned _sp = 0; while (cond) { __builtin_amdgcn_s_sleep(1); \
    if ((++_sp & 255u) == 0u) { if (xb_ld(&(bar)[XB_TMO])) break; if (_sp > XB_SPIN_CAP) { atomicAdd(&(bar)[XB_TMO], 1u); break; } } } } while (0)
struct XcdBarrier { unsigned* bar; unsigned x; volatile LAS unsigned* st; };
__device__ __forceinline__ XcdBarrier xcd_barrier_post(unsigned* bar, volatile LAS unsigned* st) {
    XcdBarrier b; b.bar = bar; b.x = xb_xcc_id(); b.st = st;
    if (threadIdx.x == 0) (void)xb_add(&bar[XB_XCNT(b.x)], 1u);
    return b;
}
__device__ __forceinline__ void xcd_barrier_complete(unsigned* bar, unsigned x, unsigned& nloc, unsigned& nx) {
    const unsigned G = gridDim.x * gridDim.y * gridDim.z;
    unsigned sum, cnt, mine, sp = 0u;
    for (;;) {
        sum = 0u; cnt = 0u; mine = 0u;
#pragma unroll
        for (unsigned j = 0; j < 16; ++j) { const unsigned c = xb_ld(&bar[XB_XCNT(j)]); sum += c; cnt += (c > 0u) ? 1u : 0u; mine = (j == x) ? c : mine; }
        if (sum == G) break;
        __builtin_amdgcn_s_sleep(1);
        if ((++sp & 255u) == 0u) { if (xb_ld(&bar[XB_TMO])) break; if (sp > XB_SPIN_CAP) { atomicAdd(&bar[XB_TMO], 1u); break; } }
    }
    nloc = mine > 0u ? mine : 1u; nx = cnt > 0u ? cnt : 1u;
}
__device__ __forceinline__ void xcd_barrier(const XcdBarrier& b, const int tid) {
    asm volatile("s_waitcnt vmcnt(0)" ::: "memory");
    __syncthreads();
    if (tid == 0) {
        unsigned* bar = b.bar;
        __builtin_amdgcn_s_waitcnt(0);
        unsigned nloc = b.st[0], nx = b.st[1];
        if (nloc == 0u) { xcd_barrier_complete(bar, b.x, nloc, nx); b.st[0] = nloc; b.st[1] = nx; }
        const unsigned old = xb_add(&bar[XB_XSUB(b.x)], 1u);
        const unsigned gen = old / nloc;
        if (old + 1u == (gen + 1u) * nloc) {
            __builtin_amdgcn_fence(__ATOMIC_RELEASE, "agent");
            asm volatile("s_waitcnt vmcnt(0)" ::: "memory");
            const unsigned og = xb_add(&bar[XB_TOP], 1u);
            const unsigned tg = og / nx;
            if (og + 1u == (tg + 1u) * nx) xb_add(&bar[XB_TOPGEN], 1u);
            else XB_SPIN(xb_ld(&bar[XB_TOPGEN]) == tg, bar);
            __builtin_amdgcn_fence(__ATOMIC_ACQUIRE, "agent");
            xb_add(&bar[XB_XGEN(b.x)], 1u);
            asm volatile("s_waitcnt vmcnt(0)" ::: "memory");
        } else {
            XB_SPIN(xb_ld(&bar[XB_XGEN(b.x)]) == gen, bar);
            __builtin_amdgcn_fence(__ATOMIC_ACQUIRE, "agent");
            asm volatile("s_waitcnt vmcnt(0)" ::: "memory");
        }
    }
    __syncthreads();
}

constexpr int NWAVES = 8;
constexpr int RING_OFF = 0, RING_BYTES = 131072;
constexpr int LDSCTL_OFF = RING_BYTES, MISC_OFF = LDSCTL_OFF + 320;
constexpr int LDS_BYTES = 147456;
static_assert(attn_body::LDS_BYTES <= RING_BYTES, "attention scratch fits the ring");

struct Args { const float* in[32]; float* out; unsigned char* ws; int ph_lo, ph_hi; };
constexpr int INTAB_OFF = LDSCTL_OFF + 1024;
__device__ __forceinline__ const float* inptr(LAS unsigned char* lds, int i) {
    const unsigned long long v = ((const LAS unsigned long long*)(lds + INTAB_OFF))[i];
    const unsigned lo = __builtin_amdgcn_readfirstlane((unsigned)v), hi = __builtin_amdgcn_readfirstlane((unsigned)(v >> 32));
    return (const float*)(GAS const float*)(((unsigned long long)hi << 32) | lo);
}
#define INP(i) inptr(F.lds, (i))
struct Frame {
    LAS unsigned char* lds; int tid, lane, wave, vcu, G, gw, NGW;
    unsigned char* ws;
};
enum { I_X = 0, I_C, I_CTX, I_CCTX, I_WMOD, I_BMOD, I_LNG, I_LNB, I_W1, I_W3, I_W2, I_WIN, I_ALAM, I_ASUB, I_CONVW, I_CONVB, I_ALOG, I_DTB, I_SSDD, I_SSDN,
       I_LRE, I_LIM, I_LSTEP, I_BRE, I_BIM, I_CRE, I_CIM, I_S5D, I_GLUW, I_GLUB, I_WBR, I_WOUT };

__device__ __forceinline__ void transpose_item64(const float* srcA, const float* srcB, int ldn, bool ffn, bf16_t* dst, int ldk, LAS bf16_t* scr  , int lane) {
    const int q = lane & 15, kr = lane >> 4; const bool isB = q >= 8; const int c = (q & 7) * 4; const float* src = isB ? srcB : srcA;
    f32x4 v[16];
#pragma unroll
    for (int i = 0; i < 16; ++i) v[i] = src ? *(const f32x4*)(src + (size_t)(4 * i + kr) * ldn + c) : (f32x4){0.f, 0.f, 0.f, 0.f};
    const int drow = ffn ? (32 * (c >> 4) + (c & 15) + (isB ? 16 : 0)) : (c + (isB ? 32 : 0));
#pragma unroll
    for (int i = 0; i < 16; ++i) { const int k = 4 * i + kr; const unsigned p01 = cvt_pk_bf16(v[i][0], v[i][1]), p23 = cvt_pk_bf16(v[i][2], v[i][3]);
        scr[(drow + 0) * 72 + k] = (bf16_t)(p01 & 0xffffu); scr[(drow + 1) * 72 + k] = (bf16_t)(p01 >> 16); scr[(drow + 2) * 72 + k] = (bf16_t)(p23 & 0xffffu); scr[(drow + 3) * 72 + k] = (bf16_t)(p23 >> 16); }
    LDS_WAIT(); asm volatile("" ::: "memory");
    const int c8 = lane & 7;
#pragma unroll
    for (int jj = 0; jj < 8; ++jj) { const int n = (lane >> 3) + 8 * jj; *(u32x4*)(dst + (size_t)n * ldk + 8 * c8) = *(const LAS u32x4*)(scr + n * 72 + 8 * c8); }
    LDS_WAIT(); asm volatile("" ::: "memory");
}
__device__ __forceinline__ void convert_layer_weights(const Args& A_, Frame& F, int l) {
    LAS bf16_t* scr = (LAS bf16_t*)(F.lds + RING_OFF + F.wave * 16384);
    unsigned char* W = F.ws + WS_W;
    constexpr int I13 = 32 * 176, I2 = 88 * 32, IIN = 32 * 212, IB = 16 * 32, IO = 32 * 32, IG = 16 * 16;
    constexpr int NIT = 2 * I13 + 2 * I2 + IIN + 3 * IB + IO + IG;
    for (int it = F.gw; it < NIT; it += F.NGW) {
        int r = it;
        if (r < 2 * I13) { const int f = r / I13; r -= f * I13; const int kb = r / 176, nb = r % 176;
            const float* w1 = INP(I_W1) + ((size_t)(l * 2 + f) * D + 64 * kb) * DFF + 32 * nb; const float* w3 = INP(I_W3) + ((size_t)(l * 2 + f) * D + 64 * kb) * DFF + 32 * nb;
            transpose_item64(w1, w3, DFF, true, (bf16_t*)(W + W_13) + ((size_t)f * N13 + 64 * nb) * D + 64 * kb, D, scr, F.lane); continue; }
        r -= 2 * I13;
        if (r < 2 * I2) { const int f = r / I2; r -= f * I2; const int kb = r / 32, nb = r % 32;
            const float* w2 = INP(I_W2) + ((size_t)(l * 2 + f) * DFF + 64 * kb) * D + 64 * nb;
            transpose_item64(w2, w2 + 32, D, false, (bf16_t*)(W + W_2) + ((size_t)f * D + 64 * nb) * DFF + 64 * kb, DFF, scr, F.lane); continue; }
        r -= 2 * I2;
        if (r < IIN) { const int kb = r / 212, nb = r % 212; const int n0 = 64 * nb; const float* wb = INP(I_WIN) + ((size_t)l * D + 64 * kb) * 13344;
            const float* sa = nullptr; const float* sb = nullptr;
            if (n0 < 6144) { sa = wb + n0; sb = sa + 32; } else if (n0 < 13312) { sa = wb + n0 + 32; sb = sa + 32; } else if (n0 == 13312) { sa = wb + 6144; }
            transpose_item64(sa, sb, 13344, false, (bf16_t*)(W + W_IN) + (size_t)n0 * D + 64 * kb, D, scr, F.lane); continue; }
        r -= IIN;
        if (r < 3 * IB) { const int jb = r / IB; r -= jb * IB; const int kb = r / 32, nb = r % 32;
            const float* w = INP(I_WBR) + ((size_t)(l * 3 + jb) * 1024 + 64 * kb) * D + 64 * nb;
            const int sp = (jb == 0) ? 0 : (jb == 1 ? 2 : 1); transpose_item64(w, w + 32, D, false, (bf16_t*)(W + W_B) + (size_t)(64 * nb) * 3072 + sp * 1024 + 64 * kb, 3072, scr, F.lane); continue; }
        r -= 3 * IB;
        if (r < IO) { const int kb = r / 32, nb = r % 32; const float* w = INP(I_WOUT) + ((size_t)l * D + 64 * kb) * D + 64 * nb;
            transpose_item64(w, w + 32, D, false, (bf16_t*)(W + W_O) + (size_t)(64 * nb) * D + 64 * kb, D, scr, F.lane); continue; }
        r -= IO;
        { const int kb = r / 16, nb = r % 16; const float* w = INP(I_GLUW) + ((size_t)l * 1024 + 64 * kb) * 1024 + 64 * nb;
            transpose_item64(w, w + 32, 1024, false, (bf16_t*)(W + W_GLU) + (size_t)(64 * nb) * 1024 + 64 * kb, 1024, scr, F.lane); }
    }
}
__device__ __forceinline__ void mod_partials(const Args& A_, Frame& F) {
    float* MODw = (float*)(F.ws + WS_MOD);
    for (int it = F.gw; it < 2 * 72 * 16; it += F.NGW) {
        const int l = it / (72 * 16), r = it % (72 * 16), ks = r / 72, cg = r % 72;
        const int col = cg * 256 + F.lane * 4; const float* w = INP(I_WMOD) + ((size_t)l * D + ks * 128) * NMOD + col;
        f32x4 a0 = {0.f, 0.f, 0.f, 0.f}, a1 = a0, a2 = a0, a3 = a0, a4 = a0;
        const float* c = INP(I_C) + ks * 128; const float* cc = INP(I_CCTX) + ks * 128;
#pragma unroll 16
        for (int k = 0; k < 128; ++k) { const f32x4 wv = *(const f32x4*)(w + (size_t)k * NMOD);
            a0 += wv * siluf_(c[k]); a1 += wv * siluf_(c[D + k]); a2 += wv * siluf_(c[2 * D + k]); a3 += wv * siluf_(c[3 * D + k]); a4 += wv * siluf_(cc[k]); }
        const int r9 = col / D; const float sc = (r9 == 2 || r9 == 8) ? 0.5f : 1.0f;
        if (ks == 0) { const f32x4 bv = *(const f32x4*)(INP(I_BMOD) + (size_t)l * NMOD + col); a0 += bv; a1 += bv; a2 += bv; a3 += bv; a4 += bv; }
        float* o = MODw + (size_t)l * 5 * NMOD + col;
#pragma unroll
        for (int e = 0; e < 4; ++e) { unsafeAtomicAdd(o + e, a0[e] * sc); unsafeAtomicAdd(o + NMOD + e, a1[e] * sc); unsafeAtomicAdd(o + 2 * NMOD + e, a2[e] * sc); unsafeAtomicAdd(o + 3 * NMOD + e, a3[e] * sc); unsafeAtomicAdd(o + 4 * NMOD + e, a4[e] * sc); }
    }
}
__device__ __forceinline__ void ln_pass(Frame& F, bool do_ln, const float* lng, const float* lnb, const float* modnext  , float* out, const float* xin = nullptr, const float* cin = nullptr) {
    float* H = (float*)(F.ws + WS_H); bf16_t* HM = (bf16_t*)(F.ws + WS_HM); float* ST = (float*)(F.ws + WS_STATS);
    for (int row = F.gw; row < R; row += F.NGW) {
        const int b = row / RB, rr = row % RB; const bool isctx = rr < CTX; const int mi = isctx ? 4 : b;
        float* hr = H + (size_t)row * D;
        const float* src = xin ? (isctx ? cin + ((size_t)b * CTX + rr) * D : xin + ((size_t)b * SEQ + (rr - CTX)) * D) : hr;
        f32x4 v[8]; float s = 0.f;
#pragma unroll
        for (int i = 0; i < 8; ++i) { v[i] = *(const f32x4*)(src + 256 * i + 4 * F.lane); s += (v[i][0] + v[i][1]) + (v[i][2] + v[i][3]); }
        if (do_ln) {
            const float mean = wave_sum(s, F.lane) * (1.f / D); float s2 = 0.f;
#pragma unroll
            for (int i = 0; i < 8; ++i) { v[i] = v[i] - mean; s2 += (v[i][0] * v[i][0] + v[i][1] * v[i][1]) + (v[i][2] * v[i][2] + v[i][3] * v[i][3]); }
            const float rstd = 1.0f / sqrtf(wave_sum(s2, F.lane) * (1.f / D) + LN_EPS);
            if (!isctx && F.lane == 0) *(f32x2*)(ST + (size_t)row * 2) = (f32x2){mean, rstd};
#pragma unroll
            for (int i = 0; i < 8; ++i) { const f32x4 g = *(const f32x4*)(lng + 256 * i + 4 * F.lane), bb = *(const f32x4*)(lnb + 256 * i + 4 * F.lane); v[i] = v[i] * rstd * g + bb; if (isctx) *(f32x4*)(hr + 256 * i + 4 * F.lane) = v[i] * DN_ALPHA; }
        } else if (isctx) {
#pragma unroll
            for (int i = 0; i < 8; ++i) *(f32x4*)(hr + 256 * i + 4 * F.lane) = v[i] * DN_ALPHA;
        } else if (F.lane == 0) *(f32x2*)(ST + (size_t)row * 2) = (f32x2){0.f, 1.f};
        if (modnext) {
            const float* sh = modnext + (size_t)mi * NMOD; const float* sc = sh + D;
#pragma unroll
            for (int i = 0; i < 8; ++i) { const f32x4 a = *(const f32x4*)(sh + 256 * i + 4 * F.lane), c = *(const f32x4*)(sc + 256 * i + 4 * F.lane); const f32x4 m = v[i] * (c + 1.0f) + a;
                u32x2 w; w.x = cvt_pk_bf16(m[0], m[1]); w.y = cvt_pk_bf16(m[2], m[3]); *(u32x2*)(HM + (size_t)row * D + 256 * i + 4 * F.lane) = w; }
        }
        if (out && !isctx) { float* orow = out + ((size_t)b * SEQ + (rr - CTX)) * D;
#pragma unroll
            for (int i = 0; i < 8; ++i) *(f32x4*)(orow + 256 * i + 4 * F.lane) = v[i]; }
    }
}

__device__ __forceinline__ void dt_tile(Frame& F, int l, int tile) {
    const bf16_t* A = (const bf16_t*)(F.ws + WS_HM) + (size_t)tile * 32 * D; const bf16_t* Bt = (const bf16_t*)(F.ws + WS_W + W_IN) + (size_t)13312 * D; float* DT = (float*)(F.ws + WS_DT);
    const int r = F.lane & 31, h = F.lane >> 5;
    f32x16 acc;
#pragma unroll
    for (int i = 0; i < 16; ++i) acc[i] = 0.f;
    const bf16_t* ap = A + (size_t)r * D + 8 * h; const bf16_t* bp = Bt + (size_t)r * D + 8 * h;
    for (int k0 = 0; k0 < 128; k0 += 16) {
        bf16x8 af[16], bfv[16];
#pragma unroll
        for (int e = 0; e < 16; ++e) { af[e] = *(const bf16x8*)(ap + 16 * (k0 + e)); bfv[e] = *(const bf16x8*)(bp + 16 * (k0 + e)); }
#pragma unroll
        for (int e = 0; e < 16; ++e) acc = __builtin_amdgcn_mfma_f32_32x32x16_bf16(af[e], bfv[e], acc, 0, 0, 0);
    }
    const float bias = INP(I_DTB)[l * 32 + r];
#pragma unroll
    for (int rg = 0; rg < 16; ++rg) { const int row = tile * 32 + (rg & 3) + 8 * (rg >> 2) + 4 * h; const float x = acc[rg] + bias; DT[(size_t)row * 32 + r] = fmaxf(x, 0.f) + log1pf(expf(-fabsf(x))); }
}
__device__ __forceinline__ void ssd_conv_pass(const Args& A_, Frame& F, int l) {
    const bf16_t* P = (const bf16_t*)(F.ws + WS_PROJ); bf16_t* XC = (bf16_t*)(F.ws + WS_HM);
    const float* cw = INP(I_CONVW) + (size_t)l * 5 * 2048; const float* cb = INP(I_CONVB) + (size_t)l * 2048;
    for (int it = F.gw; it < R * 4; it += F.NGW) {
        const int row = it >> 2, c0 = (it & 3) * 512 + F.lane * 8; const int rr = row % RB; const int lo = (rr < CTX) ? 0 : CTX, hi = (rr < CTX) ? CTX : RB;
        float acc[8];
#pragma unroll
        for (int e = 0; e < 8; ++e) acc[e] = cb[c0 + e];
#pragma unroll
        for (int k = 0; k < 5; ++k) { const int r2 = rr + k - 2;
            if (r2 >= lo && r2 < hi) { const u32x4 xv = *(const u32x4*)(P + (size_t)(row + k - 2) * LDP + PX + c0); const f32x4 w0 = *(const f32x4*)(cw + k * 2048 + c0), w1 = *(const f32x4*)(cw + k * 2048 + c0 + 4);
                acc[0] += w0[0] * bflo(xv.x); acc[1] += w0[1] * bfhi(xv.x); acc[2] += w0[2] * bflo(xv.y); acc[3] += w0[3] * bfhi(xv.y);
                acc[4] += w1[0] * bflo(xv.z); acc[5] += w1[1] * bfhi(xv.z); acc[6] += w1[2] * bflo(xv.w); acc[7] += w1[3] * bfhi(xv.w); } }
        u32x4 o; o.x = cvt_pk_bf16(siluf_(acc[0]), siluf_(acc[1])); o.y = cvt_pk_bf16(siluf_(acc[2]), siluf_(acc[3])); o.z = cvt_pk_bf16(siluf_(acc[4]), siluf_(acc[5])); o.w = cvt_pk_bf16(siluf_(acc[6]), siluf_(acc[7]));
        *(u32x4*)(XC + (size_t)row * 2048 + c0) = o;
    }
}
__device__ __forceinline__ int scan_row(int rb, int d, int step) { return d == 0 ? rb + step : (step < CTX ? rb + CTX - 1 - step : rb + (RB + CTX - 1) - step); }

__device__ __forceinline__ unsigned short bf16_1(float v) { return (unsigned short)(cvt_pk_bf16(v, 0.f) & 0xffffu); }
__device__ __forceinline__ void ssd_chain_fast(const Args& A_, Frame& F, int l, int cid) {
    constexpr int LS = 136;
    const int b = cid >> 6, d = (cid >> 5) & 1, hd = (cid >> 1) & 15, ph = cid & 1, g = hd >> 2; const int rb = b * RB;
    const bf16_t* XC = (const bf16_t*)(F.ws + WS_HM); const float* DT = (const float*)(F.ws + WS_DT); bf16_t* YD = (bf16_t*)(F.ws + WS_YD) + (size_t)d * R * 1024;
    const float a = -expf(INP(I_ALOG)[l * 32 + d * 16 + hd]);
    LAS bf16_t* Cs = (LAS bf16_t*)(F.lds); LAS bf16_t* Bs = Cs + 128 * LS; LAS bf16_t* Ms = Bs + 128 * LS; LAS bf16_t* XdT = Ms + 128 * LS; LAS bf16_t* Hb = XdT + 32 * LS;
    LAS float* csL = (LAS float*)(Hb + 32 * LS); LAS float* ecsL = csL + 128; LAS float* ewL = ecsL + 128; LAS float* misc = ewL + 128;
    const int tid = F.tid, lane = F.lane, w = F.wave, r = lane & 31, h = lane >> 5;
    f32x16 hacc;
#pragma unroll
    for (int i = 0; i < 16; ++i) hacc[i] = 0.f;
    for (int i = tid; i < 32 * LS / 2; i += 512) ((LAS unsigned*)Hb)[i] = 0u;
    u32x4 pc[4], pb[4], px; float pdt, pv0 = 0.f, pv1 = 0.f;
    const int rho0 = d ? 127 - lane : lane, rho1 = d ? 63 - lane : 64 + lane;
#define SSD_R0(k_) ((d == 0) ? rb + 128 * (k_) : ((k_) < 2 ? rb + 128 * (1 - (k_)) : rb + 256 + 128 * (33 - (k_))))
#define SSD_ISSUE(k_) do { const int r0n = SSD_R0(k_); \
        _Pragma("unroll") for (int i = 0; i < 4; ++i) { const int item = tid + 512 * i, row = item >> 4, seg = item & 15; const bf16_t* src = XC + (size_t)(r0n + row) * 2048 + g * 128 + seg * 8; pc[i] = *(const u32x4*)(src + 1536); pb[i] = *(const u32x4*)(src + 1024); } \
        { const int row = tid >> 2, seg = tid & 3; pdt = DT[(size_t)(r0n + row) * 32 + d * 16 + hd]; px = *(const u32x4*)(XC + (size_t)(r0n + row) * 2048 + hd * 64 + ph * 32 + seg * 8); } \
        if (w == 0) { pv0 = DT[(size_t)(r0n + rho0) * 32 + d * 16 + hd]; pv1 = DT[(size_t)(r0n + rho1) * 32 + d * 16 + hd]; } } while (0)
    SSD_ISSUE(0);
    for (int k = 0; k < 34; ++k) {
        const int r0 = SSD_R0(k);
        __syncthreads();
#pragma unroll
        for (int i = 0; i < 4; ++i) { const int item = tid + 512 * i, row = item >> 4, seg = item & 15; *(LAS u32x4*)(Cs + row * LS + seg * 8) = pc[i]; *(LAS u32x4*)(Bs + row * LS + seg * 8) = pb[i]; }
        { const int row = tid >> 2, seg = tid & 3; const float dtv = pdt; const u32x4 xv = px;
            LAS bf16_t* xo = XdT + (seg * 8) * LS + row;
            xo[0 * LS] = bf16_1(bflo(xv.x) * dtv); xo[1 * LS] = bf16_1(bfhi(xv.x) * dtv); xo[2 * LS] = bf16_1(bflo(xv.y) * dtv); xo[3 * LS] = bf16_1(bfhi(xv.y) * dtv);
            xo[4 * LS] = bf16_1(bflo(xv.z) * dtv); xo[5 * LS] = bf16_1(bfhi(xv.z) * dtv); xo[6 * LS] = bf16_1(bflo(xv.w) * dtv); xo[7 * LS] = bf16_1(bfhi(xv.w) * dtv); }
        if (w == 0) {
            float v0 = pv0 * a, v1 = pv1 * a;
#pragma unroll
            for (int o = 1; o < 64; o <<= 1) { const float t0 = __int_as_float(__builtin_amdgcn_ds_bpermute((lane - o) << 2, __float_as_int(v0))), t1 = __int_as_float(__builtin_amdgcn_ds_bpermute((lane - o) << 2, __float_as_int(v1))); if (lane >= o) { v0 += t0; v1 += t1; } }
            const float tot0 = __int_as_float(__builtin_amdgcn_ds_bpermute(63 << 2, __float_as_int(v0))); v1 += tot0;
            const float cend = __int_as_float(__builtin_amdgcn_ds_bpermute(63 << 2, __float_as_int(v1)));
            csL[rho0] = v0; csL[rho1] = v1; ecsL[rho0] = __builtin_amdgcn_exp2f(v0 * 1.4426950408889634f); ecsL[rho1] = __builtin_amdgcn_exp2f(v1 * 1.4426950408889634f);
            ewL[rho0] = __builtin_amdgcn_exp2f((cend - v0) * 1.4426950408889634f); ewL[rho1] = __builtin_amdgcn_exp2f((cend - v1) * 1.4426950408889634f);
            if (lane == 0) misc[0] = __builtin_amdgcn_exp2f(cend * 1.4426950408889634f);
        }
        if (k + 1 < 34) SSD_ISSUE(k + 1);
        __syncthreads();
        { const int lt = w >> 1;
#pragma unroll
          for (int q = 0; q < 2; ++q) { const int st = (w & 1) * 2 + q; const bool zero = (d == 0) ? (st > lt) : (st < lt);
            f32x16 acc;
#pragma unroll
            for (int i = 0; i < 16; ++i) acc[i] = 0.f;
            if (!zero) {
#pragma unroll
                for (int ks = 0; ks < 8; ++ks) { const bf16x8 af = *(const LAS bf16x8*)(Cs + (32 * lt + r) * LS + 16 * ks + 8 * h), bfv = *(const LAS bf16x8*)(Bs + (32 * st + r) * LS + 16 * ks + 8 * h);
                    acc = __builtin_amdgcn_mfma_f32_32x32x16_bf16(af, bfv, acc, 0, 0, 0); } }
            const int scol = 32 * st + r; const float css = csL[scol];
#pragma unroll
            for (int rg = 0; rg < 16; ++rg) { const int lrow = 32 * lt + (rg & 3) + 8 * (rg >> 2) + 4 * h; const bool valid = (d == 0) ? (scol <= lrow) : (scol >= lrow);
                const float v = valid ? acc[rg] * __builtin_amdgcn_exp2f((csL[lrow] - css) * 1.4426950408889634f) : 0.f; Ms[lrow * LS + scol] = bf16_1(v); } } }
        __syncthreads();
        if (w < 4) { const int lt = w;
            f32x16 acc;
#pragma unroll
            for (int i = 0; i < 16; ++i) acc[i] = 0.f;
#pragma unroll
            for (int ks = 0; ks < 8; ++ks) { const bf16x8 af = *(const LAS bf16x8*)(Cs + (32 * lt + r) * LS + 16 * ks + 8 * h), bfv = *(const LAS bf16x8*)(Hb + r * LS + 16 * ks + 8 * h);
                acc = __builtin_amdgcn_mfma_f32_32x32x16_bf16(af, bfv, acc, 0, 0, 0); }
#pragma unroll
            for (int rg = 0; rg < 16; ++rg) acc[rg] *= ecsL[32 * lt + (rg & 3) + 8 * (rg >> 2) + 4 * h];
#pragma unroll
            for (int ks = 0; ks < 8; ++ks) { const bool skip = (d == 0) ? (16 * ks >= 32 * (lt + 1)) : (16 * ks + 15 < 32 * lt);
                if (!skip) { const bf16x8 af = *(const LAS bf16x8*)(Ms + (32 * lt + r) * LS + 16 * ks + 8 * h), bfv = *(const LAS bf16x8*)(XdT + r * LS + 16 * ks + 8 * h);
                    acc = __builtin_amdgcn_mfma_f32_32x32x16_bf16(af, bfv, acc, 0, 0, 0); } }
            bf16_t* yo = YD + (size_t)(r0 + 32 * lt + 4 * h) * 1024 + hd * 64 + ph * 32 + r;
#pragma unroll
            for (int rg = 0; rg < 16; ++rg) yo[(size_t)((rg & 3) + 8 * (rg >> 2)) * 1024] = bf16_1(acc[rg]);
        } else { const int nt = w - 4; const float eend = misc[0];
#pragma unroll
            for (int i = 0; i < 16; ++i) hacc[i] *= eend;
#pragma unroll
            for (int ks = 0; ks < 8; ++ks) { const int k0 = 16 * ks + 8 * h; const u32x4 xa = *(const LAS u32x4*)(XdT + r * LS + k0); const f32x4 e0 = *(const LAS f32x4*)(ewL + k0), e1 = *(const LAS f32x4*)(ewL + k0 + 4);
                u32x4 aw; aw.x = cvt_pk_bf16(bflo(xa.x) * e0[0], bfhi(xa.x) * e0[1]); aw.y = cvt_pk_bf16(bflo(xa.y) * e0[2], bfhi(xa.y) * e0[3]); aw.z = cvt_pk_bf16(bflo(xa.z) * e1[0], bfhi(xa.z) * e1[1]); aw.w = cvt_pk_bf16(bflo(xa.w) * e1[2], bfhi(xa.w) * e1[3]);
                const LAS bf16_t* bp = Bs + k0 * LS + 32 * nt + r; u32x4 bw;
                bw.x = (unsigned)bp[0 * LS] | ((unsigned)bp[1 * LS] << 16); bw.y = (unsigned)bp[2 * LS] | ((unsigned)bp[3 * LS] << 16); bw.z = (unsigned)bp[4 * LS] | ((unsigned)bp[5 * LS] << 16); bw.w = (unsigned)bp[6 * LS] | ((unsigned)bp[7 * LS] << 16);
                hacc = __builtin_amdgcn_mfma_f32_32x32x16_bf16(__builtin_bit_cast(bf16x8, aw), __builtin_bit_cast(bf16x8, bw), hacc, 0, 0, 0); }
        }
        __syncthreads();
        if (w >= 4) { const int nt = w - 4;
#pragma unroll
            for (int rg = 0; rg < 16; ++rg) Hb[((rg & 3) + 8 * (rg >> 2) + 4 * h) * LS + 32 * nt + r] = bf16_1(hacc[rg]); }
    }
    __syncthreads();
#undef SSD_R0
#undef SSD_ISSUE
}
__device__ __forceinline__ void s5_setup(const Args& A_, Frame& F, int l) {
    LAS float* Pre = (LAS float*)(F.lds); LAS float* Pim = Pre + 2 * 17 * 64; LAS float* BBr = Pim + 2 * 17 * 64; LAS float* BBi = BBr + 2 * 64 * 16; LAS float* Kt = BBi + 2 * 64 * 16;
    bf16_t* Bt1 = (bf16_t*)(F.ws + WS_S5M); bf16_t* Bt2 = Bt1 + (size_t)64 * 512 * 256; float* A16 = (float*)(F.ws + WS_S5A);
    const int tid = F.tid;
    for (int g = blockIdx.x; g < 64; g += F.G) {
        if (tid < 128) { const int d = tid >> 6, n = tid & 63; const int pg_ = (l * 2 + d) * 64 + g;
            const float lre = INP(I_LRE)[pg_ * 64 + n], lim = INP(I_LIM)[pg_ * 64 + n], step = expf(INP(I_LSTEP)[pg_]);
            for (int dl = 0; dl <= 16; ++dl) { const float mag = expf(lre * step * (float)dl), ang = lim * step * (float)dl; Pre[(d * 17 + dl) * 64 + n] = mag * cosf(ang); Pim[(d * 17 + dl) * 64 + n] = mag * sinf(ang); }
            const float abr = Pre[(d * 17 + 1) * 64 + n], abi = Pim[(d * 17 + 1) * 64 + n];
            const float den = lre * lre + lim * lim; const float kre = ((abr - 1.f) * lre + abi * lim) / den, kim = (abi * lre - (abr - 1.f) * lim) / den;
            const float* br = INP(I_BRE) + ((size_t)pg_ * 64 + n) * 16; const float* bi = INP(I_BIM) + ((size_t)pg_ * 64 + n) * 16;
            for (int i = 0; i < 16; ++i) { const float x = br[i], y = bi[i]; BBr[(d * 64 + n) * 16 + i] = kre * x - kim * y; BBi[(d * 64 + n) * 16 + i] = kre * y + kim * x; }
            A16[((d * 64 + g) * 64 + n) * 2] = Pre[(d * 17 + 16) * 64 + n]; A16[((d * 64 + g) * 64 + n) * 2 + 1] = Pim[(d * 17 + 16) * 64 + n]; }
        __syncthreads();
        for (int q = 0; q < 16; ++q) { const int idx = tid + 512 * q; const int d = idx >> 12, dl = (idx >> 8) & 15, o = (idx >> 4) & 15, i = idx & 15; const int pg_ = (l * 2 + d) * 64 + g;
            const float* cr = INP(I_CRE) + ((size_t)pg_ * 16 + o) * 64; const float* ci = INP(I_CIM) + ((size_t)pg_ * 16 + o) * 64; float acc = 0.f;
            for (int n = 0; n < 64; ++n) { const float pr = Pre[(d * 17 + dl) * 64 + n], pi = Pim[(d * 17 + dl) * 64 + n], br = BBr[(d * 64 + n) * 16 + i], bi = BBi[(d * 64 + n) * 16 + i];
                acc += cr[n] * (pr * br - pi * bi) - ci[n] * (pr * bi + pi * br); }
            Kt[idx] = acc; }
        __syncthreads();
        for (int q = 0; q < 16; ++q) { const int item = tid + 512 * q; const int c1 = item >> 5, kb = (item & 31) * 8; const int rin = kb >> 4, i0 = kb & 15, rout = c1 >> 4, o = c1 & 15;
            float v[8];
#pragma unroll
            for (int e = 0; e < 8; ++e) { const int i = i0 + e; float x = 0.f; if (rout >= rin) x += Kt[((0 * 16 + (rout - rin)) * 16 + o) * 16 + i]; if (rin >= rout) x += Kt[((1 * 16 + (rin - rout)) * 16 + o) * 16 + i];
                if (rin == rout && i == o) x += INP(I_S5D)[l * 1024 + 16 * g + i]; v[e] = x; }
            u32x4 w; w.x = cvt_pk_bf16(v[0], v[1]); w.y = cvt_pk_bf16(v[2], v[3]); w.z = cvt_pk_bf16(v[4], v[5]); w.w = cvt_pk_bf16(v[6], v[7]);
            *(u32x4*)(Bt1 + ((size_t)g * 512 + c1) * 256 + kb) = w; }
        for (int q = 0; q < 16; ++q) { const int item = tid + 512 * q; const int c1 = item >> 5, kb = (item & 31) * 8; const int rin = kb >> 4, i0 = kb & 15; const int d = c1 >> 7, part = (c1 >> 6) & 1, n = c1 & 63;
            const int ex = (d == 0) ? 15 - rin : rin; const float pr = Pre[(d * 17 + ex) * 64 + n], pi = Pim[(d * 17 + ex) * 64 + n];
            float v[8];
#pragma unroll
            for (int e = 0; e < 8; ++e) { const float br = BBr[(d * 64 + n) * 16 + i0 + e], bi = BBi[(d * 64 + n) * 16 + i0 + e]; v[e] = part ? (pr * bi + pi * br) : (pr * br - pi * bi); }
            u32x4 w; w.x = cvt_pk_bf16(v[0], v[1]); w.y = cvt_pk_bf16(v[2], v[3]); w.z = cvt_pk_bf16(v[4], v[5]); w.w = cvt_pk_bf16(v[6], v[7]);
            *(u32x4*)(Bt1 + ((size_t)g * 512 + 256 + c1) * 256 + kb) = w; }
        for (int q = 0; q < 16; ++q) { const int item = tid + 512 * q; const int c2 = item >> 5, kb = (item & 31) * 8; const int rout = c2 >> 4, o = c2 & 15; const int d = kb >> 7, part = (kb >> 6) & 1, n0 = kb & 63; const int pg_ = (l * 2 + d) * 64 + g;
            const int ex = (d == 0) ? rout + 1 : 16 - rout; const float* cr = INP(I_CRE) + ((size_t)pg_ * 16 + o) * 64 + n0; const float* ci = INP(I_CIM) + ((size_t)pg_ * 16 + o) * 64 + n0;
            float v[8];
#pragma unroll
            for (int e = 0; e < 8; ++e) { const float pr = Pre[(d * 17 + ex) * 64 + n0 + e], pi = Pim[(d * 17 + ex) * 64 + n0 + e]; v[e] = part ? -(cr[e] * pi + ci[e] * pr) : (cr[e] * pr - ci[e] * pi); }
            u32x4 w; w.x = cvt_pk_bf16(v[0], v[1]); w.y = cvt_pk_bf16(v[2], v[3]); w.z = cvt_pk_bf16(v[4], v[5]); w.w = cvt_pk_bf16(v[6], v[7]);
            *(u32x4*)(Bt2 + ((size_t)g * 256 + c2) * 256 + kb) = w; }
        __syncthreads();
    }
}
__device__ __forceinline__ void s5_carry(Frame& F, int cid) {
    const int b = cid >> 7, d = (cid >> 6) & 1, g = cid & 63, n = F.lane;
    const float* ST = (const float*)(F.ws + WS_S5ST) + ((size_t)g * S5M + b * 272) * 256 + d * 128 + n; bf16_t* HP = (bf16_t*)(F.ws + WS_S5H) + ((size_t)g * 1280 + b * 272) * 256 + d * 128 + n;
    const float* A16 = (const float*)(F.ws + WS_S5A); const float ar = A16[((d * 64 + g) * 64 + n) * 2], ai = A16[((d * 64 + g) * 64 + n) * 2 + 1];
    float hr = 0.f, hi_ = 0.f;
    for (int k0 = 0; k0 < 272; k0 += 34) {
        float sr[34], si[34]; int cc[34];
#pragma unroll
        for (int e = 0; e < 34; ++e) { const int k = k0 + e; cc[e] = (d == 0) ? k : (k < 16 ? 15 - k : 287 - k); sr[e] = ST[(size_t)cc[e] * 256]; si[e] = ST[(size_t)cc[e] * 256 + 64]; }
#pragma unroll
        for (int e = 0; e < 34; ++e) { HP[(size_t)cc[e] * 256] = (bf16_t)(cvt_pk_bf16(hr, 0.f) & 0xffffu); HP[(size_t)cc[e] * 256 + 64] = (bf16_t)(cvt_pk_bf16(hi_, 0.f) & 0xffffu);
            const float nr = ar * hr - ai * hi_ + sr[e], ni = ar * hi_ + ai * hr + si[e]; hr = nr; hi_ = ni; }
    }
}
__device__ __forceinline__ void mixer_finalize(const Args& A_, Frame& F, int l) {
    bf16_t* P = (bf16_t*)(F.ws + WS_PROJ); const bf16_t* O0 = (const bf16_t*)(F.ws + WS_O); const bf16_t* O1 = O0 + (size_t)R * 1024;
    const bf16_t* XC = (const bf16_t*)(F.ws + WS_HM); const bf16_t* YD0 = (const bf16_t*)(F.ws + WS_YD); const bf16_t* YD1 = YD0 + (size_t)R * 1024;
        const float lam_init = 0.8f - 0.6f * expf(-0.3f * (float)l);
    const float* lv = INP(I_ALAM) + l * 256;
    const float s01 = wave_sum(lv[F.lane] * lv[64 + F.lane], F.lane), s23 = wave_sum(lv[128 + F.lane] * lv[192 + F.lane], F.lane);
    const float lam = expf(s01) - expf(s23) + lam_init;
    const int c0 = F.lane * 16;
    for (int row = F.gw; row < R; row += F.NGW) {
        { const u32x4 a0 = *(const u32x4*)(O0 + (size_t)row * 1024 + c0), a1 = *(const u32x4*)(O0 + (size_t)row * 1024 + c0 + 8);
          const u32x4 b0 = *(const u32x4*)(O1 + (size_t)row * 1024 + c0), b1 = *(const u32x4*)(O1 + (size_t)row * 1024 + c0 + 8);
          float v[16];
#define DIF(i, wa, wb) v[2 * (i)] = bflo(wa) - lam * bflo(wb); v[2 * (i) + 1] = bfhi(wa) - lam * bfhi(wb);
          DIF(0, a0.x, b0.x) DIF(1, a0.y, b0.y) DIF(2, a0.z, b0.z) DIF(3, a0.w, b0.w) DIF(4, a1.x, b1.x) DIF(5, a1.y, b1.y) DIF(6, a1.z, b1.z) DIF(7, a1.w, b1.w)
#undef DIF
          float ss = 0.f;
#pragma unroll
          for (int e = 0; e < 16; ++e) ss += v[e] * v[e];
          ss += shx(ss, 1, F.lane); ss += shx(ss, 2, F.lane); ss += shx(ss, 4, F.lane);
          const float rs = (1.0f / sqrtf(ss * (1.f / 128.f) + RMS_EPS)) * (1.0f - lam_init);
          const float* sw = INP(I_ASUB) + l * 128 + (c0 & 127);
          u32x4 o0, o1;
          o0.x = cvt_pk_bf16(v[0] * rs * sw[0], v[1] * rs * sw[1]); o0.y = cvt_pk_bf16(v[2] * rs * sw[2], v[3] * rs * sw[3]); o0.z = cvt_pk_bf16(v[4] * rs * sw[4], v[5] * rs * sw[5]); o0.w = cvt_pk_bf16(v[6] * rs * sw[6], v[7] * rs * sw[7]);
          o1.x = cvt_pk_bf16(v[8] * rs * sw[8], v[9] * rs * sw[9]); o1.y = cvt_pk_bf16(v[10] * rs * sw[10], v[11] * rs * sw[11]); o1.z = cvt_pk_bf16(v[12] * rs * sw[12], v[13] * rs * sw[13]); o1.w = cvt_pk_bf16(v[14] * rs * sw[14], v[15] * rs * sw[15]);
          *(u32x4*)(P + (size_t)row * LDP + PQ + c0) = o0; *(u32x4*)(P + (size_t)row * LDP + PQ + c0 + 8) = o1; }
        { const float dsk = INP(I_SSDD)[l * 16 + (c0 >> 6)];
          float v[16];
#pragma unroll
          for (int hh = 0; hh < 2; ++hh) { const u32x4 x = *(const u32x4*)(XC + (size_t)row * 2048 + c0 + 8 * hh), y0 = *(const u32x4*)(YD0 + (size_t)row * 1024 + c0 + 8 * hh), y1 = *(const u32x4*)(YD1 + (size_t)row * 1024 + c0 + 8 * hh), z = *(const u32x4*)(P + (size_t)row * LDP + PZ + c0 + 8 * hh);
#define SG(i, wx, wy0, wy1, wz) v[8 * hh + 2 * (i)] = (bflo(wx) * dsk + bflo(wy0) + bflo(wy1)) * bflo(wz); v[8 * hh + 2 * (i) + 1] = (bfhi(wx) * dsk + bfhi(wy0) + bfhi(wy1)) * bfhi(wz);
              SG(0, x.x, y0.x, y1.x, z.x) SG(1, x.y, y0.y, y1.y, z.y) SG(2, x.z, y0.z, y1.z, z.z) SG(3, x.w, y0.w, y1.w, z.w)
#undef SG
          }
          float ss = 0.f;
#pragma unroll
          for (int e = 0; e < 16; ++e) ss += v[e] * v[e];
          ss += shx(ss, 1, F.lane); ss += shx(ss, 2, F.lane); ss += shx(ss, 4, F.lane); ss += shx(ss, 8, F.lane);
          const float rs = 1.0f / sqrtf(ss * (1.f / 256.f) + RMS_EPS);
          const float* nw = INP(I_SSDN) + l * 1024 + c0;
          u32x4 o0, o1;
          o0.x = cvt_pk_bf16(v[0] * rs * nw[0], v[1] * rs * nw[1]); o0.y = cvt_pk_bf16(v[2] * rs * nw[2], v[3] * rs * nw[3]); o0.z = cvt_pk_bf16(v[4] * rs * nw[4], v[5] * rs * nw[5]); o0.w = cvt_pk_bf16(v[6] * rs * nw[6], v[7] * rs * nw[7]);
          o1.x = cvt_pk_bf16(v[8] * rs * nw[8], v[9] * rs * nw[9]); o1.y = cvt_pk_bf16(v[10] * rs * nw[10], v[11] * rs * nw[11]); o1.z = cvt_pk_bf16(v[12] * rs * nw[12], v[13] * rs * nw[13]); o1.w = cvt_pk_bf16(v[14] * rs * nw[14], v[15] * rs * nw[15]);
          *(u32x4*)(P + (size_t)row * LDP + PV + c0) = o0; *(u32x4*)(P + (size_t)row * LDP + PV + c0 + 8) = o1; }
    }
}


__global__ void __launch_bounds__(NWAVES * 64, 2) trunk_fwd(Args args) {
    extern __shared__ __attribute__((aligned(16))) unsigned char lds_raw[];
    Frame F;
    F.lds = (LAS unsigned char*)lds_raw;
    F.tid = threadIdx.x; F.lane = F.tid & 63; F.wave = __builtin_amdgcn_readfirstlane(F.tid >> 6);
    F.G = gridDim.x; { const int bx = blockIdx.x; F.vcu = (F.G % 8 == 0) ? (bx % 8) * (F.G / 8) + bx / 8 : bx; }
    F.gw = F.vcu * NWAVES + F.wave; F.NGW = F.G * NWAVES;
    F.ws = args.ws;
    volatile LAS unsigned* MISC = (volatile LAS unsigned*)(F.lds + MISC_OFF);
    for (int u = F.tid; u < (LDS_BYTES - LDSCTL_OFF) / 4; u += NWAVES * 64) ((LAS unsigned*)(F.lds + LDSCTL_OFF))[u] = 0u;
    __syncthreads();
    if (threadIdx.x < 32) ((LAS unsigned long long*)(F.lds + INTAB_OFF))[threadIdx.x] = (unsigned long long)args.in[threadIdx.x];
    __syncthreads();
    (void)xcd_barrier_post((unsigned*)(args.ws + WS_CTL) + CW_BAR, MISC + 8);
    const int lo = args.ph_lo, hi = args.ph_hi;
    const int wave0 = __builtin_amdgcn_readfirstlane((int)threadIdx.x >> 6);
    int pid = 0;
#define PH_BEGIN if (pid >= lo && pid < hi) { GAS unsigned char* wsg_ = (GAS unsigned char*)args.ws; int tid_; asm volatile("v_mbcnt_lo_u32_b32 %1, -1, 0\n\tv_mbcnt_hi_u32_b32 %1, -1, %1 ; PHASE_MARK_BEGIN %2" : "+s"(wsg_), "=v"(tid_) : "i"(__LINE__) : "memory"); tid_ += wave0 * 64; unsigned char* ws = (unsigned char*)wsg_; F.ws = ws; F.tid = tid_; F.lane = tid_ & 63; F.wave = __builtin_amdgcn_readfirstlane(tid_ >> 6); F.gw = F.vcu * NWAVES + F.wave;
#define PH_END   asm volatile("; PHASE_MARK_END %0" :: "i"(__LINE__)); if (pid + 1 < hi) { XcdBarrier bar_; bar_.bar = (unsigned*)(args.ws + WS_CTL) + CW_BAR; bar_.x = xb_xcc_id(); bar_.st = (volatile LAS unsigned*)(F.lds + MISC_OFF) + 8; xcd_barrier(bar_, wave0 * 64 + lane_now()); } } ++pid;

#define MOD ((float*)(ws + WS_MOD))
#define Hbuf ((float*)(ws + WS_H))
#define HM ((bf16_t*)(ws + WS_HM))
#define PROJ ((bf16_t*)(ws + WS_PROJ))
#define ROPEC ((float*)(ws + WS_ROPE))
#define ROPES (ROPEC + 1024)
#define WGT (ws + WS_W)

    PH_BEGIN
        s5_setup(args, F, 0);
        mod_partials(args, F);
        if (F.gw == 1) { float* idn = (float*)(ws + WS_IDENT); for (int i = F.lane; i < 2048; i += 64) { idn[i] = 1.0f; idn[2048 + i] = 0.0f; } }
        if (F.gw == 0) {
#pragma unroll
            for (int i = 0; i < 16; ++i) { const int idx = i * 64 + F.lane, pos = idx >> 4, f = idx & 15; const float inv = powf(10000.0f, -(float)f / 16.0f); const float ang = (float)pos * inv; ROPEC[idx] = cosf(ang); ROPES[idx] = sinf(ang); } }
    PH_END
    PH_BEGIN
        convert_layer_weights(args, F, 0);
        ln_pass(F, false, nullptr, nullptr, MOD, nullptr, INP(I_X), INP(I_CTX));
    PH_END

    for (int s = 0; s < 6; ++s) {
        const int l = s / 3, j = s - 3 * l;
        if (j != 1) {
            const int f = j >> 1;
            PH_BEGIN
                const int lat = (l == 1 && j == 2); pg8::Gemm g{D, D, D}; pg8::StaticOrder S; S.init(lat ? 64 : NPAN, N13 / 256, F.G, (int)blockIdx.x, HM, D, (const bf16_t*)(WGT + W_13) + (size_t)f * N13 * D, D, D, lat);
                EpiSwiGLU E{PROJ};
                pg8::gemm_phase<EpiSwiGLU, pg8::StaticOrder>(F.lds + RING_OFF, g, S, E, F.tid);
            PH_END
        } else {
            PH_BEGIN
                pg8::Gemm g{D, D, D}; pg8::StaticOrder S; S.init(NPAN, LDP / 256, F.G, (int)blockIdx.x, HM, D, (const bf16_t*)(WGT + W_IN), D, D);
                EpiProj E{PROJ, (float*)(ws + WS_DT), ROPEC, ROPES};
                pg8::gemm_phase<EpiProj, pg8::StaticOrder>(F.lds + RING_OFF, g, S, E, F.tid);
                { const int nfull = (NPAN * (LDP / 256)) % F.G;
                  if ((int)blockIdx.x >= nfull) { const int nw = (F.G - nfull) * NWAVES; for (int t = ((int)blockIdx.x - nfull) * NWAVES + F.wave; t < R / 32; t += nw) dt_tile(F, l, t); } }
            PH_END
            PH_BEGIN
                ssd_conv_pass(args, F, l);
                { pg8::Gemm g{0, 256, 256}; S5AOrder S{F.G, (int)blockIdx.x, (const char*)(PROJ + PU), (const char*)(ws + WS_S5M)};
                  EpiS5A E{(bf16_t*)(ws + WS_YS), (float*)(ws + WS_S5ST)};
                  pg8::gemm_phase<EpiS5A, S5AOrder, 1>(F.lds + RING_OFF, g, S, E, F.tid); }
            PH_END
            PH_BEGIN
                if (F.wave < 2) s5_carry(F, (int)blockIdx.x * 2 + F.wave);
                ssd_chain_fast(args, F, l, (int)blockIdx.x);
                {
                    bf16_t* Obuf = (bf16_t*)(ws + WS_O);
                    for (int i = 0;; ++i) { const int idx = i * F.G + F.vcu; if (idx >= 1024 + (l == 0 ? 64 : 0)) break;
                        int b, hh, q0, seq;
                        if (idx < 1024) { b = idx >> 8; hh = (idx >> 4) & 15; q0 = b * RB + CTX + (idx & 15) * 256; seq = RB; }
                        else { const int k = idx - 1024; b = k >> 4; hh = k & 15; q0 = b * RB; seq = CTX; }
                        const bf16_t* Q0 = PROJ + (size_t)q0 * LDP + PQ + hh * 64; const bf16_t* Kh = PROJ + (size_t)(b * RB) * LDP + PK + hh * 64; const bf16_t* Vh = PROJ + (size_t)(b * RB) * LDP + PV + (hh >> 1) * 128;
                        bf16_t* O0 = Obuf + (size_t)(hh & 1) * R * 1024 + (size_t)q0 * 1024 + (hh >> 1) * 128;
                        attn128::unit((const attn128::bf16*)Q0, (const attn128::bf16*)Kh, (const attn128::bf16*)Vh, O0, seq, (char*)lds_raw + RING_OFF, F.tid);
                    }
                }
            PH_END
            PH_BEGIN
                mixer_finalize(args, F, l);
                { pg8::Gemm g{256, 256, 256}; S5COrder S{F.G, (int)blockIdx.x, (const char*)(ws + WS_S5H), (const char*)((bf16_t*)(ws + WS_S5M) + (size_t)64 * 512 * 256)};
                  EpiS5C E{(const bf16_t*)(ws + WS_YS), PROJ};
                  pg8::gemm_phase<EpiS5C, S5COrder>(F.lds + RING_OFF, g, S, E, F.tid); }
            PH_END
            PH_BEGIN
                pg8::Gemm g{LDP, 1024, 1024}; pg8::StaticOrder S; S.init(l == 1 ? 64 : NPAN, 4, F.G, (int)blockIdx.x, PROJ + PU, LDP, (const bf16_t*)(WGT + W_GLU), 1024, 1024, l == 1);
                EpiGlu E{PROJ, INP(I_GLUB) + l * 1024};
                pg8::gemm_phase<EpiGlu, pg8::StaticOrder>(F.lds + RING_OFF, g, S, E, F.tid);
            PH_END
            PH_BEGIN
                pg8::Gemm g{LDP, 3072, 3072}; pg8::StaticOrder S; S.init(l == 1 ? 64 : NPAN, 8, F.G, (int)blockIdx.x, PROJ, LDP, (const bf16_t*)(WGT + W_B), 3072, 3072, l == 1);
                EpiMerge E{PROJ, HM};
                pg8::gemm_phase<EpiMerge, pg8::StaticOrder, 0, true>(F.lds + RING_OFF, g, S, E, F.tid);
            PH_END
        }
        PH_BEGIN
            const int RK = (j == 1) ? D : DFF; const bf16_t* RA = (j == 1) ? HM : PROJ; const bf16_t* RBt = (j == 1) ? (const bf16_t*)(WGT + W_O) : (const bf16_t*)(WGT + W_2) + (size_t)(j >> 1) * D * DFF;
            const int lat = (l == 1 && j >= 1); pg8::Gemm g{RK, RK, RK}; pg8::StaticOrder S; S.init(64, D / 256, F.G, (int)blockIdx.x, RA, RK, RBt, RK, RK, 1, lat ? 0 : 128);
            const float* lg_ = (s == 0) ? (const float*)(ws + WS_IDENT) : INP(I_LNG) + (size_t)(s - 1) * D; const float* lb_ = (s == 0) ? (const float*)(ws + WS_IDENT) + 2048 : INP(I_LNB) + (size_t)(s - 1) * D;
            EpiResid E{Hbuf, MOD + (size_t)l * 5 * NMOD + (3 * j + 2) * D, lg_, lb_, (s == 0) ? INP(I_X) : nullptr};
            pg8::gemm_phase<EpiResid, pg8::StaticOrder>(F.lds + RING_OFF, g, S, E, F.tid);
        PH_END
        PH_BEGIN
            const bool fin = (s == 5);
            const int ln_ = (j == 2) ? l + 1 : l, jn = (j == 2) ? 0 : j + 1;
            ln_pass(F, true, INP(I_LNG) + (size_t)(l * 3 + j) * D, INP(I_LNB) + (size_t)(l * 3 + j) * D, fin ? nullptr : MOD + (size_t)ln_ * 5 * NMOD + 3 * jn * D, fin ? args.out : nullptr);
            if (s == 2) { s5_setup(args, F, 1); __syncthreads(); convert_layer_weights(args, F, 1); }
        PH_END
    }
#undef PH_BEGIN
#undef PH_END
}

static int count_phases() { int n = 2; for (int s = 0; s < 6; ++s) n += ((s % 3) != 1 ? 1 : 6) + 2; return n; }
extern "C" void kernel_launch(void* const* d_in, const int* in_sizes, int n_in, void* d_out, int out_size, void* d_ws, size_t ws_size, hipStream_t stream) {
    static int grid = 0;
    if (grid == 0) {
        if (n_in != 32 || out_size != NB * SEQ * D || ws_size < WS_END) { fprintf(stderr, "kernel_launch: unexpected shapes (n_in %d, out %d, ws %zu < %zu)\n", n_in, out_size, ws_size, (size_t)WS_END); grid = -1; return; }
        int dev = 0, cus = 0, per_cu = 0;
        if (hipGetDevice(&dev) != hipSuccess || hipDeviceGetAttribute(&cus, hipDeviceAttributeMultiprocessorCount, dev) != hipSuccess) { grid = -1; return; }
        if (hipFuncSetAttribute((const void*)trunk_fwd, hipFuncAttributeMaxDynamicSharedMemorySize, LDS_BYTES) != hipSuccess) { fprintf(stderr, "kernel_launch: hipFuncSetAttribute failed\n"); grid = -1; return; }
        if (hipOccupancyMaxActiveBlocksPerMultiprocessor(&per_cu, (const void*)trunk_fwd, NWAVES * 64, LDS_BYTES) != hipSuccess || per_cu < 1) fprintf(stderr, "kernel_launch: occupancy query says %d\n", per_cu);
        (void)hipGetLastError();
        grid = cus;
    }
    if (grid < 0) return;
    (void)in_sizes;
    if (hipMemsetAsync((char*)d_ws + WS_CTL, 0, 2 * MiB  , stream) != hipSuccess) return;
    Args a{};
    for (int i = 0; i < 32; ++i) a.in[i] = (const float*)d_in[i];
    a.out = (float*)d_out; a.ws = (unsigned char*)d_ws;
    const int nph = count_phases();
#if MK_PER_PHASE
    for (int p = 0; p < nph; ++p) { a.ph_lo = p; a.ph_hi = p + 1; hipLaunchKernelGGL(trunk_fwd, dim3(grid), dim3(NWAVES * 64), LDS_BYTES, stream, a); }
#else
    a.ph_lo = 0; a.ph_hi = nph;
    hipLaunchKernelGGL(trunk_fwd, dim3(grid), dim3(NWAVES * 64), LDS_BYTES, stream, a);
#endif
    const hipError_t le = hipPeekAtLastError();
    if (le != hipSuccess) fprintf(stderr, "kernel_launch: launch failed: %s\n", hipGetErrorName(le));
}
```

Before: 10.43 ms.

## Store residual stream in fp16 and quantize merge gates to uint8

```diff
diff --git a/kernel.hip b/kernel.hip
--- a/kernel.hip
+++ b/kernel.hip
@@ -37,6 +37,7 @@
 constexpr size_t WS_MODP = 3 * MiB;
 constexpr size_t WS_DT = 15 * MiB;
 constexpr size_t WS_H = 18 * MiB;
+constexpr size_t WS_HC = WS_H + 68 * MiB;
 constexpr size_t WS_HM = 154 * MiB;
 constexpr size_t WS_PROJ = 222 * MiB;
 constexpr size_t WS_O = 664 * MiB;
@@ -56,6 +57,10 @@
 __device__ __forceinline__ float bflo(unsigned u) { return __uint_as_float(u << 16); }
 __device__ __forceinline__ float bfhi(unsigned u) { return __uint_as_float(u & 0xffff0000u); }
 __device__ __forceinline__ float bf1(bf16_t h) { return __uint_as_float((unsigned)h << 16); }
+typedef _Float16 h16x2 __attribute__((ext_vector_type(2)));
+typedef _Float16 h16x4 __attribute__((ext_vector_type(4)));
+__device__ __forceinline__ f32x4 ld_h4(const _Float16* p) { const h16x4 h = *(const h16x4*)p; return (f32x4){(float)h[0], (float)h[1], (float)h[2], (float)h[3]}; }
+__device__ __forceinline__ void st_h4(_Float16* p, f32x4 v) { h16x4 h; h[0] = (_Float16)v[0]; h[1] = (_Float16)v[1]; h[2] = (_Float16)v[2]; h[3] = (_Float16)v[3]; *(h16x4*)p = h; }
 __device__ __forceinline__ float sigmoidf_(float x) { return __builtin_amdgcn_rcpf(1.0f + __builtin_amdgcn_exp2f(-1.4426950408889634f * x)); }
 __device__ __forceinline__ float siluf_(float x) { return x * sigmoidf_(x); }
 __device__ __forceinline__ int lane_now() { int l; asm volatile("v_mbcnt_lo_u32_b32 %0, -1, 0\n\tv_mbcnt_hi_u32_b32 %0, -1, %0" : "=v"(l)); return l; }
@@ -198,11 +203,12 @@
     }
 };
 struct EpiResid {
-    float* H; const float* gate; const float* lng; const float* lnb; const float* xsrc;
+    _Float16* H; float* HC; const float* gate; const float* lng; const float* lnb; const float* stats;
     __device__ __forceinline__ void operator()(const f32x4 (&acc)[2][2][4][2], const pg8::Unit& u, int wr, int wc, int, int) const { const int ln_ = lane_now(); const int fr = ln_ & 15, fq = ln_ >> 4;
         const int pp = u.pm % PPB, mi = (pp == 0) ? 4 : (u.pm / PPB);
-        const int row0 = u.pm * 256 + wr * 64 + fr, col0 = u.pn * 256 + wc * 32 + 4 * fq;
+        const int rl0 = wr * 64 + fr, col0 = u.pn * 256 + wc * 32 + 4 * fq;
         if (u.aux) {
+            float* hc = HC + (size_t)(u.pm / PPB) * 256 * D;
 #pragma unroll
             for (int bj = 0; bj < 2; ++bj)
 #pragma unroll
@@ -210,11 +216,10 @@
 #pragma unroll
                     for (int ai = 0; ai < 2; ++ai)
 #pragma unroll
-                        for (int m = 0; m < 4; ++m) { float* p = H + (size_t)(row0 + ai * 128 + m * 16) * D + col0 + bj * 128 + n * 16; const f32x4 v = gv * acc[ai][bj][m][n];
+                        for (int m = 0; m < 4; ++m) { float* p = hc + (size_t)(rl0 + ai * 128 + m * 16) * D + col0 + bj * 128 + n * 16; const f32x4 v = gv * acc[ai][bj][m][n];
                             unsafeAtomicAdd(p, v[0]); unsafeAtomicAdd(p + 1, v[1]); unsafeAtomicAdd(p + 2, v[2]); unsafeAtomicAdd(p + 3, v[3]); } }
             return;
         }
-        const float* tsrc = xsrc ? xsrc + (size_t)((u.pm / PPB) * 16 + (pp - 1)) * 256 * D : H + (size_t)u.pm * 256 * D;
 #pragma unroll
         for (int bj = 0; bj < 2; ++bj)
 #pragma unroll
@@ -223,9 +228,9 @@
 #pragma unroll
                 for (int ai = 0; ai < 2; ++ai)
 #pragma unroll
-                    for (int m = 0; m < 4; ++m) { const size_t row = (size_t)(row0 + ai * 128 + m * 16); float* p = H + row * D + c; const f32x4 t = *(const f32x4*)(tsrc + (row - (size_t)u.pm * 256) * D + c);
-                        const f32x2 st = *(const f32x2*)((const float*)((const char*)H - WS_H + WS_STATS) + row * 2);
-                        *(f32x4*)p = (t - st.x) * st.y * g4 + b4 + gv * acc[ai][bj][m][n]; } }
+                    for (int m = 0; m < 4; ++m) { const size_t row = (size_t)(u.pm * 256 + rl0 + ai * 128 + m * 16); _Float16* p = H + row * D + c; const f32x4 t = ld_h4(p);
+                        const f32x2 st = *(const f32x2*)(stats + row * 2);
+                        st_h4(p, (t - st.x) * st.y * g4 + b4 + gv * acc[ai][bj][m][n]); } }
     }
 };
 struct EpiProj {
@@ -262,6 +267,11 @@
                     else if (mode == 3) {
 #pragma unroll
                         for (int e = 0; e < 4; ++e) { v0[e] = sigmoidf_(v0[e]); v1[e] = sigmoidf_(v1[e]); } }
+                    if (mode == 3) { unsigned char* gb = (unsigned char*)(P + (size_t)(u.pm * 256 + rl) * LDP + PG) + (col0 - PG) + bj * 128;
+                        unsigned q0 = 0, q1 = 0;
+#pragma unroll
+                        for (int e = 0; e < 4; ++e) { q0 |= (unsigned)fmaxf(__builtin_rintf(v0[e] * 255.0f), 1.0f) << (8 * e); q1 |= (unsigned)fmaxf(__builtin_rintf(v1[e] * 255.0f), 1.0f) << (8 * e); }
+                        *(unsigned*)gb = q0; *(unsigned*)(gb + 16) = q1; continue; }
                     v0 = v0 * sc; v1 = v1 * sc;
                     u32x2 w0, w1; w0.x = cvt_pk_bf16(v0[0], v0[1]); w0.y = cvt_pk_bf16(v0[2], v0[3]); w1.x = cvt_pk_bf16(v1[0], v1[1]); w1.y = cvt_pk_bf16(v1[2], v1[3]);
                     *(u32x2*)(rowp + bj * 128) = w0; *(u32x2*)(rowp + bj * 128 + 16) = w1; } }
@@ -286,19 +296,19 @@
 };
 struct EpiMerge {
     const bf16_t* P; bf16_t* MIXB;
-    static __device__ __forceinline__ int goff(int seg) { return PG + (seg == 0 ? 0 : (seg == 1 ? 4096 : 2048)); }
+    static __device__ __forceinline__ int goff(int seg) { return (seg == 0 ? 0 : (seg == 1 ? 4096 : 2048)); }
     __device__ __forceinline__ void mid(f32x4 (&acc)[2][2][4][2], const pg8::Unit& u, int seg, int wr, int wc) const {
         const int ln_ = lane_now(); const int fr = ln_ & 15, fq = ln_ >> 4;
         const int row0 = u.pm * 256 + wr * 64 + fr, col0 = u.pn * 256 + wc * 32 + 4 * fq; const int gp = goff(seg - 1), gn = goff(seg);
 #pragma unroll
         for (int ai = 0; ai < 2; ++ai) {
-            u32x2 a[4][2][2], b[4][2][2];
-#pragma unroll
-            for (int m = 0; m < 4; ++m) { const bf16_t* rp = P + (size_t)(row0 + ai * 128 + m * 16) * LDP + col0;
+            unsigned a[4][2][2], b[4][2][2];
+#pragma unroll
+            for (int m = 0; m < 4; ++m) { const unsigned char* rp = (const unsigned char*)(P + (size_t)(row0 + ai * 128 + m * 16) * LDP + PG) + col0;
 #pragma unroll
                 for (int bj = 0; bj < 2; ++bj)
 #pragma unroll
-                    for (int n = 0; n < 2; ++n) { a[m][bj][n] = *(const u32x2*)(rp + gp + bj * 128 + n * 16); b[m][bj][n] = *(const u32x2*)(rp + gn + bj * 128 + n * 16); } }
+                    for (int n = 0; n < 2; ++n) { a[m][bj][n] = *(const unsigned*)(rp + gp + bj * 128 + n * 16); b[m][bj][n] = *(const unsigned*)(rp + gn + bj * 128 + n * 16); } }
             asm volatile("s_waitcnt vmcnt(0)" ::: "memory");
 #pragma unroll
             for (int m = 0; m < 4; ++m)
@@ -306,8 +316,8 @@
                 for (int bj = 0; bj < 2; ++bj)
 #pragma unroll
                     for (int n = 0; n < 2; ++n) { f32x4 r;
-                        r[0] = bflo(a[m][bj][n].x) * __builtin_amdgcn_rcpf(fmaxf(bflo(b[m][bj][n].x), 1e-30f)); r[1] = bfhi(a[m][bj][n].x) * __builtin_amdgcn_rcpf(fmaxf(bfhi(b[m][bj][n].x), 1e-30f));
-                        r[2] = bflo(a[m][bj][n].y) * __builtin_amdgcn_rcpf(fmaxf(bflo(b[m][bj][n].y), 1e-30f)); r[3] = bfhi(a[m][bj][n].y) * __builtin_amdgcn_rcpf(fmaxf(bfhi(b[m][bj][n].y), 1e-30f));
+#pragma unroll
+                        for (int e = 0; e < 4; ++e) r[e] = (float)((a[m][bj][n] >> (8 * e)) & 255u) * __builtin_amdgcn_rcpf((float)((b[m][bj][n] >> (8 * e)) & 255u));
                         acc[ai][bj][m][n] = acc[ai][bj][m][n] * r; }
             asm volatile("" ::: "memory"); }
     }
@@ -320,8 +330,10 @@
 #pragma unroll
                 for (int bj = 0; bj < 2; ++bj)
 #pragma unroll
-                    for (int n = 0; n < 2; ++n) { const int c = col0 + bj * 128 + n * 16; const u32x2 gv = *(const u32x2*)(P + row * LDP + gl + c);
-                        f32x4 v = acc[ai][bj][m][n]; v[0] *= fmaxf(bflo(gv.x), 1e-30f); v[1] *= fmaxf(bfhi(gv.x), 1e-30f); v[2] *= fmaxf(bflo(gv.y), 1e-30f); v[3] *= fmaxf(bfhi(gv.y), 1e-30f);
+                    for (int n = 0; n < 2; ++n) { const int c = col0 + bj * 128 + n * 16; const unsigned gv = *(const unsigned*)((const unsigned char*)(P + row * LDP + PG) + gl + c);
+                        f32x4 v = acc[ai][bj][m][n];
+#pragma unroll
+                        for (int e = 0; e < 4; ++e) v[e] *= (float)((gv >> (8 * e)) & 255u) * (1.0f / 255.0f);
                         u32x2 w; w.x = cvt_pk_bf16(v[0], v[1]); w.y = cvt_pk_bf16(v[2], v[3]); *(u32x2*)(MIXB + row * D + c) = w; } }
     }
 };
@@ -377,200 +389,6 @@
                         u32x2 w; w.x = cvt_pk_bf16(v[0], v[1]); w.y = cvt_pk_bf16(v[2], v[3]); *(u32x2*)(P + row * LDP + PU + 16 * g + 4 * fq) = w; } } }
     }
 };
-
-namespace attn_body {
-using bf16 = __hip_bfloat16;
-constexpr int NW = 8, QBLK = 32, KVBLK = 64;
-constexpr int PQKV = LDP, PO = 1024;
-__device__ __forceinline__ int crow(int r, int hi) { return (r & 3) + 8 * (r >> 2) + 4 * hi; }
-#define SBAR() __builtin_amdgcn_sched_barrier(0)
-constexpr int NSLOT = 3, SLOTB = 8192;
-constexpr int LDS_K = 0, LDS_V = NSLOT * SLOTB, LDS_WS = 2 * NSLOT * SLOTB, LDS_OST = LDS_WS + NW * 64 * 4, LDS_BYTES = LDS_OST + NW * 4096;
-__device__ __forceinline__ void glds16(const void* gsrc, unsigned lds_dst) { unsigned keep;
-  asm volatile("s_mov_b32 %0, m0\n\ts_mov_b32 m0, %2\n\ts_nop 0\n\tglobal_load_lds_dwordx4 %1, off\n\ts_mov_b32 m0, %0" : "=&s"(keep) : "v"(gsrc), "s"(lds_dst) : "memory"); }
-__device__ __forceinline__ float max3f(float a, float b, float c) { float r; asm("v_max3_f32 %0, %1, %2, %3" : "=v"(r) : "v"(a), "v"(b), "v"(c)); return r; }
-__device__ __forceinline__ float max2f(float a, float b) { float r; asm("v_max_f32_e32 %0, %1, %2" : "=v"(r) : "v"(a), "v"(b)); return r; }
-__device__ __forceinline__ float fadd_s(float a, float b) { float r; asm("v_add_f32_e32 %0, %1, %2" : "=v"(r) : "v"(a), "v"(b)); return r; }
-__device__ __forceinline__ float fsub_s(float a, float b) { float r; asm("v_sub_f32_e32 %0, %1, %2" : "=v"(r) : "v"(a), "v"(b)); return r; }
-typedef float f32x2_t __attribute__((ext_vector_type(2))); typedef __bf16 bf16x2_t __attribute__((ext_vector_type(2)));
-__device__ __forceinline__ unsigned cvtpk_s(float lo, float hi) { f32x2_t v = {lo, hi}; bf16x2_t b = __builtin_convertvector(v, bf16x2_t); return __builtin_bit_cast(unsigned, b); }
-#define WAIT_BAR(N) asm volatile("s_waitcnt vmcnt(" #N ") lgkmcnt(0)\n\ts_barrier" ::: "memory")
-__device__ __forceinline__ void qkt(f32x16& p0, f32x16& p1, const char* Kslot, const bf16x8* qr, const f32x16& negm, int r32, int hi) {
-  const char* kb = Kslot + hi * 1024 + r32 * 16;
-#pragma unroll
-  for (int d0 = 0; d0 < 4; ++d0) {
-    const bf16x8 b0 = *reinterpret_cast<const bf16x8*>(kb + d0 * 2048);
-    const bf16x8 b1 = *reinterpret_cast<const bf16x8*>(kb + d0 * 2048 + 512);
-    if (d0 == 0) { p0 = __builtin_amdgcn_mfma_f32_32x32x16_bf16(b0, qr[0], negm, 0, 0, 0); p1 = __builtin_amdgcn_mfma_f32_32x32x16_bf16(b1, qr[0], negm, 0, 0, 0); }
-    else { p0 = __builtin_amdgcn_mfma_f32_32x32x16_bf16(b0, qr[d0], p0, 0, 0, 0); p1 = __builtin_amdgcn_mfma_f32_32x32x16_bf16(b1, qr[d0], p1, 0, 0, 0); } }
-}
-typedef __attribute__((address_space(3))) const char* lds_cptr;
-typedef short v4i16_t __attribute__((ext_vector_type(4)));
-__device__ __forceinline__ void kload8(bf16x8* kf, lds_cptr kp) {
-  kf[0] = *(const __attribute__((address_space(3))) bf16x8*)(kp);        kf[1] = *(const __attribute__((address_space(3))) bf16x8*)(kp + 512);
-  kf[2] = *(const __attribute__((address_space(3))) bf16x8*)(kp + 2048); kf[3] = *(const __attribute__((address_space(3))) bf16x8*)(kp + 2560);
-  kf[4] = *(const __attribute__((address_space(3))) bf16x8*)(kp + 4096); kf[5] = *(const __attribute__((address_space(3))) bf16x8*)(kp + 4608);
-  kf[6] = *(const __attribute__((address_space(3))) bf16x8*)(kp + 6144); kf[7] = *(const __attribute__((address_space(3))) bf16x8*)(kp + 6656);
-}
-__device__ __forceinline__ void kload2(bf16x8* kf, lds_cptr kp, int j) { kf[2 * j] = *(const __attribute__((address_space(3))) bf16x8*)(kp + j * 2048); kf[2 * j + 1] = *(const __attribute__((address_space(3))) bf16x8*)(kp + j * 2048 + 512); }
-__device__ __forceinline__ s16x4 vtr(lds_cptr p) { return __builtin_bit_cast(s16x4, __builtin_amdgcn_ds_read_tr16_b64_v4i16((__attribute__((address_space(3))) v4i16_t*)p)); }
-__device__ __forceinline__ float rowmax(const f32x16& p0, const f32x16& p1) {
-  float a = max3f(p0[0], p0[1], p1[0]), b = max3f(p0[2], p0[3], p1[1]); a = max3f(a, p1[2], p1[3]);
-#pragma unroll
-  for (int r = 4; r < 16; r += 4) { a = max3f(a, p0[r], p0[r + 1]); b = max3f(b, p0[r + 2], p0[r + 3]); a = max3f(a, p1[r], p1[r + 1]); b = max3f(b, p1[r + 2], p1[r + 3]); }
-  const float m = max2f(a, b);
-  auto rr = __builtin_amdgcn_permlane32_swap(__float_as_uint(m), __float_as_uint(m), false, false);
-  return max2f(__uint_as_float(rr[0]), __uint_as_float(rr[1]));
-}
-__device__ __forceinline__ void pv(f32x16* o, int vb, bf16x8 pa0, bf16x8 pa1, bf16x8 pa2, bf16x8 pa3) {
-#pragma unroll
-  for (int d0 = 0; d0 < 2; ++d0) { s16x4 lo[4], hi[4];
-#pragma unroll
-    for (int ks = 0; ks < 4; ++ks) {
-      asm volatile("ds_read_b64_tr_b16 %0,%1 offset:%c2" : "=&v"(lo[ks]) : "v"(vb), "i"(d0 * 4096 + ks * 1024) : "memory");
-      asm volatile("ds_read_b64_tr_b16 %0,%1 offset:%c2" : "=&v"(hi[ks]) : "v"(vb), "i"(d0 * 4096 + ks * 1024 + 512) : "memory"); }
-    asm volatile("s_waitcnt lgkmcnt(0)" ::: "memory"); SBAR();
-#define PK(k) (bf16x8){lo[k][0], lo[k][1], lo[k][2], lo[k][3], hi[k][0], hi[k][1], hi[k][2], hi[k][3]}
-    o[d0] = __builtin_amdgcn_mfma_f32_32x32x16_bf16(pa0, PK(0), o[d0], 0, 0, 0);
-    o[d0] = __builtin_amdgcn_mfma_f32_32x32x16_bf16(pa1, PK(1), o[d0], 0, 0, 0);
-    o[d0] = __builtin_amdgcn_mfma_f32_32x32x16_bf16(pa2, PK(2), o[d0], 0, 0, 0);
-    o[d0] = __builtin_amdgcn_mfma_f32_32x32x16_bf16(pa3, PK(3), o[d0], 0, 0, 0);
-#undef PK
-  }
-}
-template <int THRL> __device__ __forceinline__ void attn_unit(const bf16* Q0, const bf16* __restrict__ Kh, const bf16* __restrict__ Vh, bf16* O0, const int NT, char* shm, const int tid) {
-  const int lane = tid & 63, r32 = lane & 31, hi = lane >> 5; const int wid = __builtin_amdgcn_readfirstlane(tid >> 6);
-  const bf16* Qw = Q0 + (long)(wid * QBLK) * PQKV;
-  const unsigned lds0 = (unsigned)(uintptr_t)shm;
-  float* wsf = (float*)(shm + LDS_WS) + wid * 64;
-  const bf16* ksrc = Kh + (long)lane * PQKV + wid * 8;
-  const bf16* vsrc = Vh + (long)(16 * (wid & 3) + (lane >> 2)) * PQKV + (wid >> 2) * 32 + (lane & 3) * 8;
-  const unsigned kdst = lds0 + LDS_K + wid * 1024, vdst = lds0 + LDS_V + wid * 1024;
-#define DMA_K(t, slot) glds16(ksrc + (long)(t) * KVBLK * PQKV, (unsigned)__builtin_amdgcn_readfirstlane(kdst + (slot)))
-#define DMA_V(t, slot) glds16(vsrc + (long)(t) * KVBLK * PQKV, (unsigned)__builtin_amdgcn_readfirstlane(vdst + (slot)))
-  const int vb0 = (int)(lds0 + LDS_V) + ((lane >> 4) & 1) * 32 + (lane & 3) * 8 + (4 * hi + ((lane & 15) >> 2)) * 64;
-  const char* Kbase = shm + LDS_K; bf16x8 kf[8];
-  const lds_cptr shm3 = (lds_cptr)shm; const lds_cptr kp0 = shm3 + LDS_K + hi * 1024 + r32 * 16; const lds_cptr vp0 = shm3 + LDS_V + ((lane >> 4) & 1) * 32 + (lane & 3) * 8 + (4 * hi + ((lane & 15) >> 2)) * 64;
-  DMA_K(0, 0); DMA_V(0, 0); DMA_K(1, SLOTB);
-  bf16x8 qr[4];
-#pragma unroll
-  for (int d0 = 0; d0 < 4; ++d0) qr[d0] = *reinterpret_cast<const bf16x8*>(&Qw[(long)r32 * PQKV + d0 * 16 + hi * 8]);
-  float zf_; asm volatile("v_mov_b32 %0, 0" : "=v"(zf_)); float mhat = 0.f, l_reg = 0.f; f32x16 o[2], negm;
-  _Pragma("unroll") for (int r = 0; r < 16; ++r) { o[0][r] = zf_; o[1][r] = zf_; negm[r] = zf_; } asm volatile("" : "+v"(negm));
-  bool resc = false;
-#define START(P0, P1) do { const float rm = rowmax(P0, P1); resc = false; \
-    { const float dl = rm; mhat = fadd_s(mhat, dl); \
-      _Pragma("unroll") for (int r = 0; r < 16; ++r) { P0[r] = fsub_s(P0[r], dl); P1[r] = fsub_s(P1[r], dl); } \
-      _Pragma("unroll") for (int r = 0; r < 16; ++r) negm[r] = -mhat; asm volatile("" : "+v"(negm)); } \
-    _Pragma("unroll") for (int r = 0; r < 16; ++r) P0[r] = __builtin_amdgcn_exp2f(P0[r]); } while (0)
-#define RESC() do { if (resc) { asm volatile("s_waitcnt lgkmcnt(0)" ::: "memory"); \
-      _Pragma("unroll") for (int d_ = 0; d_ < 2; ++d_) _Pragma("unroll") for (int r = 0; r < 16; ++r) o[d_][r] *= wsf[crow(r, hi)]; } } while (0)
-  f32x16 pA0, pA1, pB0, pB1;
-  int sl_prev = 0, sl_cur = 0, sl_next = SLOTB;
-#define ROT() do { sl_prev = sl_cur; sl_cur = sl_next; sl_next = (sl_next == (NSLOT - 1) * SLOTB) ? 0 : sl_next + SLOTB; } while (0)
-  DMA_K(2, 2 * SLOTB);
-  WAIT_BAR(3);
-  qkt(pA0, pA1, Kbase, qr, negm, r32, hi); asm volatile("s_nop 15\n\ts_nop 7" : "+v"(pA0), "+v"(pA1));
-  START(pA0, pA1);
-  _Pragma("unroll") for (int r = 0; r < 16; ++r) pA1[r] = __builtin_amdgcn_exp2f(pA1[r]);
-  WAIT_BAR(0);
-  DMA_K(3, 0); DMA_V(1, SLOTB);
-  ROT();
-  kload8(kf, kp0 + sl_cur);
-  WAIT_BAR(2);
-  s16x4 vlo[8], vhi[8]; u32x4 pw0, pw1, pw2, pw3;
-#define PKW(P, B) cvtpk_s(P[B], P[B + 1])
-#define PAF(k) __builtin_bit_cast(bf16x8, pw##k)
-#define VFR(i) (bf16x8){vlo[i][0], vlo[i][1], vlo[i][2], vlo[i][3], vhi[i][0], vhi[i][1], vhi[i][2], vhi[i][3]}
-#define PIN(x) asm volatile("" : "+v"(x))
-#define MX3(a, b, c) __builtin_fmaxf(__builtin_fmaxf((a), (b)), (c))
-#define GAPA(MF, A0, A1, A2, A3, W0, W1, PW) do { MF; sacc += A0; sacc += A1; sacc += A2; sacc += A3; PIN(sacc); W0; W1; PIN(PW); SBAR(); } while (0)
-#define EX(v) __builtin_amdgcn_exp2f(v)
-#define GAPB(MF, X, B) do { MF; X[B] = EX(X[B]); X[B + 1] = EX(X[B + 1]); X[B + 2] = EX(X[B + 2]); X[B + 3] = EX(X[B + 3]); PIN(X); SBAR(); } while (0)
-#define VRD(i) do { vlo[i] = vtr(vp_ + (((i) >> 2) * 4096 + ((i) & 3) * 1024)); vhi[i] = vtr(vp_ + (((i) >> 2) * 4096 + ((i) & 3) * 1024 + 512)); } while (0)
-#define KRD(G, j) do { if (G) { kload2(kf, kp0 + sl_next, j); SBAR(); } } while (0)
-#define STEP(C0, C1, P0, P1, t, GK, GV, GL) do { SBAR(); \
-    const lds_cptr vp_ = vp0 + sl_prev; \
-    VRD(0); SBAR(); float sacc = (P0[0] + P0[1]); \
-    GAPA(C0 = __builtin_amdgcn_mfma_f32_32x32x16_bf16(kf[0], qr[0], negm, 0, 0, 0), P0[2], P0[3], P0[4], P0[5],     pw0[0] = PKW(P0, 0), pw0[1] = PKW(P0, 2), pw0); \
-    VRD(4); SBAR(); GAPA(C1 = __builtin_amdgcn_mfma_f32_32x32x16_bf16(kf[1], qr[0], negm, 0, 0, 0), P0[6], P0[7], P0[8], P0[9],     pw0[2] = PKW(P0, 4), pw0[3] = PKW(P0, 6), pw0); \
-    VRD(1); SBAR(); GAPA(C0 = __builtin_amdgcn_mfma_f32_32x32x16_bf16(kf[2], qr[1], C0, 0, 0, 0),   P0[10], P0[11], P0[12], P0[13], pw1[0] = PKW(P0, 8), pw1[1] = PKW(P0, 10), pw1); \
-    VRD(5); SBAR(); GAPA(C1 = __builtin_amdgcn_mfma_f32_32x32x16_bf16(kf[3], qr[1], C1, 0, 0, 0),   P0[14], P0[15], P1[0], P1[1],   pw1[2] = PKW(P0, 12), pw1[3] = PKW(P0, 14), pw1); \
-    VRD(2); SBAR(); GAPA(C0 = __builtin_amdgcn_mfma_f32_32x32x16_bf16(kf[4], qr[2], C0, 0, 0, 0),   P1[2], P1[3], P1[4], P1[5],     pw2[0] = PKW(P1, 0), pw2[1] = PKW(P1, 2), pw2); \
-    VRD(6); SBAR(); GAPA(C1 = __builtin_amdgcn_mfma_f32_32x32x16_bf16(kf[5], qr[2], C1, 0, 0, 0),   P1[6], P1[7], P1[8], P1[9],     pw2[2] = PKW(P1, 4), pw2[3] = PKW(P1, 6), pw2); \
-    VRD(3); SBAR(); GAPA(C0 = __builtin_amdgcn_mfma_f32_32x32x16_bf16(kf[6], qr[3], C0, 0, 0, 0),   P1[10], P1[11], P1[12], P1[13], pw3[0] = PKW(P1, 8), pw3[1] = PKW(P1, 10), pw3); \
-    VRD(7); SBAR(); GAPA(C1 = __builtin_amdgcn_mfma_f32_32x32x16_bf16(kf[7], qr[3], C1, 0, 0, 0),   P1[14], P1[15], 0.f, 0.f,       pw3[2] = PKW(P1, 12), pw3[3] = PKW(P1, 14), pw3); \
-    l_reg += sacc; \
-    if (GK) { DMA_K((t) + 3, sl_cur); } if (GV) { DMA_V((t) + 1, sl_next); } \
-    { float a = MX3(C0[0], C0[1], C1[0]), b = MX3(C0[2], C0[3], C1[1]); a = MX3(a, C1[2], C1[3]); \
-      _Pragma("unroll") for (int r = 4; r < 16; r += 4) { a = MX3(a, C0[r], C0[r + 1]); b = MX3(b, C0[r + 2], C0[r + 3]); a = MX3(a, C1[r], C1[r + 1]); b = MX3(b, C1[r + 2], C1[r + 3]); } \
-      float rm = __builtin_fmaxf(a, b); { auto rr = __builtin_amdgcn_permlane32_swap(__float_as_uint(rm), __float_as_uint(rm), false, false); rm = __builtin_fmaxf(__uint_as_float(rr[0]), __uint_as_float(rr[1])); } \
-      resc = false; \
-      if (__builtin_expect(__any(rm > (float)THRL), 0)) { const float dl = __builtin_fmaxf(rm, 0.f); mhat += dl; \
-        _Pragma("unroll") for (int r = 0; r < 16; ++r) { C0[r] -= dl; C1[r] -= dl; } \
-        _Pragma("unroll") for (int r = 0; r < 16; ++r) negm[r] = -mhat; asm volatile("" : "+v"(negm)); \
-        const float f = __builtin_amdgcn_exp2f(-dl); l_reg *= f; if (hi == 0) wsf[r32] = f; resc = true; } } \
-    SBAR(); \
-    GAPB(o[0] = __builtin_amdgcn_mfma_f32_32x32x16_bf16(PAF(0), VFR(0), o[0], 0, 0, 0), C0, 0); \
-    GAPB(o[1] = __builtin_amdgcn_mfma_f32_32x32x16_bf16(PAF(0), VFR(4), o[1], 0, 0, 0), C0, 4); \
-    KRD(GL, 0); GAPB(o[0] = __builtin_amdgcn_mfma_f32_32x32x16_bf16(PAF(1), VFR(1), o[0], 0, 0, 0), C0, 8); \
-    KRD(GL, 1); GAPB(o[1] = __builtin_amdgcn_mfma_f32_32x32x16_bf16(PAF(1), VFR(5), o[1], 0, 0, 0), C0, 12); \
-    KRD(GL, 2); GAPB(o[0] = __builtin_amdgcn_mfma_f32_32x32x16_bf16(PAF(2), VFR(2), o[0], 0, 0, 0), C1, 0); \
-    KRD(GL, 3); GAPB(o[1] = __builtin_amdgcn_mfma_f32_32x32x16_bf16(PAF(2), VFR(6), o[1], 0, 0, 0), C1, 4); \
-    GAPB(o[0] = __builtin_amdgcn_mfma_f32_32x32x16_bf16(PAF(3), VFR(3), o[0], 0, 0, 0), C1, 8); \
-    GAPB(o[1] = __builtin_amdgcn_mfma_f32_32x32x16_bf16(PAF(3), VFR(7), o[1], 0, 0, 0), C1, 12); \
-    } while (0)
-  int t = 1;
-  for (; t + 5 < NT; t += 2) {
-    STEP(pB0, pB1, pA0, pA1, t, true, true, true);     WAIT_BAR(2); RESC(); ROT();
-    STEP(pA0, pA1, pB0, pB1, t + 1, true, true, true); WAIT_BAR(2); RESC(); ROT();
-  }
-#define ENDW(tt) do { if ((tt) + 3 < NT) { WAIT_BAR(2); } else if ((tt) + 2 < NT) { WAIT_BAR(1); } else { WAIT_BAR(0); } } while (0)
-  for (; t + 1 < NT; t += 2) {
-    STEP(pB0, pB1, pA0, pA1, t, (t + 3 < NT), (t + 1 < NT), (t + 1 < NT));         ENDW(t);     RESC(); ROT();
-    STEP(pA0, pA1, pB0, pB1, t + 1, (t + 4 < NT), (t + 2 < NT), (t + 2 < NT));     ENDW(t + 1); RESC(); ROT();
-  }
-  STEP(pB0, pB1, pA0, pA1, NT - 1, false, false, false); RESC();
-  { float sacc = pB0[0] + pB0[1]; _Pragma("unroll") for (int r = 2; r < 16; ++r) sacc += pB0[r]; _Pragma("unroll") for (int r = 0; r < 16; ++r) sacc += pB1[r]; l_reg += sacc;
-    pw0 = (u32x4){PKW(pB0, 0), PKW(pB0, 2), PKW(pB0, 4), PKW(pB0, 6)}; pw1 = (u32x4){PKW(pB0, 8), PKW(pB0, 10), PKW(pB0, 12), PKW(pB0, 14)}; pw2 = (u32x4){PKW(pB1, 0), PKW(pB1, 2), PKW(pB1, 4), PKW(pB1, 6)}; pw3 = (u32x4){PKW(pB1, 8), PKW(pB1, 10), PKW(pB1, 12), PKW(pB1, 14)};
-    SBAR(); pv(o, vb0 + sl_cur, PAF(0), PAF(1), PAF(2), PAF(3)); }
-#undef PKW
-#undef PAF
-#undef VFR
-#undef PIN
-#undef MX3
-#undef GAPA
-#undef GAPB
-#undef EX
-#undef VRD
-#undef KRD
-#undef STEP
-#undef ENDW
-  { auto rr = __builtin_amdgcn_permlane32_swap(__float_as_uint(l_reg), __float_as_uint(l_reg), false, false); l_reg = __uint_as_float(rr[0]) + __uint_as_float(rr[1]); }
-  if (hi == 0) wsf[32 + r32] = l_reg; asm volatile("s_waitcnt lgkmcnt(0)" ::: "memory");
-  float rli[16];
-#pragma unroll
-  for (int r = 0; r < 16; ++r) rli[r] = __builtin_amdgcn_rcpf(wsf[32 + crow(r, hi)]);
-  bf16* Ow = O0 + (long)(wid * QBLK) * PO;
-  { bf16* stg = (bf16*)(shm + LDS_OST) + wid * 2048;
-#pragma unroll
-    for (int r = 0; r < 16; ++r) { const int orow = crow(r, hi);
-#pragma unroll
-      for (int d0 = 0; d0 < 2; ++d0) stg[orow * 64 + d0 * 32 + r32] = __float2bfloat16(o[d0][r] * rli[r]); }
-    asm volatile("s_waitcnt lgkmcnt(0)" ::: "memory");
-#pragma unroll
-    for (int i = 0; i < 4; ++i) { const int row = i * 8 + (lane >> 3), ch = lane & 7; const u32x4 v = *(const u32x4*)(stg + row * 64 + ch * 8); *(u32x4*)(Ow + (long)row * PO + ch * 8) = v; } }
-  asm volatile("s_waitcnt lgkmcnt(0)\n\ts_barrier" ::: "memory");
-#undef DMA_K
-#undef DMA_V
-#undef START
-#undef RESC
-#undef ROT
-}
-#undef SBAR
-#undef WAIT_BAR
-}
-
 
 namespace attn128 {
 using bf16 = __hip_bfloat16;
@@ -770,7 +588,7 @@
 constexpr int RING_OFF = 0, RING_BYTES = 131072;
 constexpr int LDSCTL_OFF = RING_BYTES, MISC_OFF = LDSCTL_OFF + 320;
 constexpr int LDS_BYTES = 147456;
-static_assert(attn_body::LDS_BYTES <= RING_BYTES, "attention scratch fits the ring");
+static_assert(attn128::SHM_ATTN <= (size_t)RING_BYTES, "attention scratch fits the ring");
 
 struct Args { const float* in[32]; float* out; unsigned char* ws; int ph_lo, ph_hi; };
 constexpr int INTAB_OFF = LDSCTL_OFF + 1024;
@@ -851,14 +669,23 @@
     }
 }
 __device__ __forceinline__ void ln_pass(Frame& F, bool do_ln, const float* lng, const float* lnb, const float* modnext  , float* out, const float* xin = nullptr, const float* cin = nullptr) {
-    float* H = (float*)(F.ws + WS_H); bf16_t* HM = (bf16_t*)(F.ws + WS_HM); float* ST = (float*)(F.ws + WS_STATS);
+    _Float16* H = (_Float16*)(F.ws + WS_H); float* HC = (float*)(F.ws + WS_HC); bf16_t* HM = (bf16_t*)(F.ws + WS_HM); float* ST = (float*)(F.ws + WS_STATS);
     for (int row = F.gw; row < R; row += F.NGW) {
         const int b = row / RB, rr = row % RB; const bool isctx = rr < CTX; const int mi = isctx ? 4 : b;
-        float* hr = H + (size_t)row * D;
-        const float* src = xin ? (isctx ? cin + ((size_t)b * CTX + rr) * D : xin + ((size_t)b * SEQ + (rr - CTX)) * D) : hr;
+        float* hc = HC + ((size_t)b * CTX + rr) * D; _Float16* hr = H + (size_t)row * D;
         f32x4 v[8]; float s = 0.f;
-#pragma unroll
-        for (int i = 0; i < 8; ++i) { v[i] = *(const f32x4*)(src + 256 * i + 4 * F.lane); s += (v[i][0] + v[i][1]) + (v[i][2] + v[i][3]); }
+        if (xin) { const float* src = isctx ? cin + ((size_t)b * CTX + rr) * D : xin + ((size_t)b * SEQ + (rr - CTX)) * D;
+#pragma unroll
+            for (int i = 0; i < 8; ++i) v[i] = *(const f32x4*)(src + 256 * i + 4 * F.lane);
+        } else if (isctx) {
+#pragma unroll
+            for (int i = 0; i < 8; ++i) v[i] = *(const f32x4*)(hc + 256 * i + 4 * F.lane);
+        } else {
+#pragma unroll
+            for (int i = 0; i < 8; ++i) v[i] = ld_h4(hr + 256 * i + 4 * F.lane);
+        }
+#pragma unroll
+        for (int i = 0; i < 8; ++i) s += (v[i][0] + v[i][1]) + (v[i][2] + v[i][3]);
         if (do_ln) {
             const float mean = wave_sum(s, F.lane) * (1.f / D); float s2 = 0.f;
 #pragma unroll
@@ -866,11 +693,15 @@
             const float rstd = 1.0f / sqrtf(wave_sum(s2, F.lane) * (1.f / D) + LN_EPS);
             if (!isctx && F.lane == 0) *(f32x2*)(ST + (size_t)row * 2) = (f32x2){mean, rstd};
 #pragma unroll
-            for (int i = 0; i < 8; ++i) { const f32x4 g = *(const f32x4*)(lng + 256 * i + 4 * F.lane), bb = *(const f32x4*)(lnb + 256 * i + 4 * F.lane); v[i] = v[i] * rstd * g + bb; if (isctx) *(f32x4*)(hr + 256 * i + 4 * F.lane) = v[i] * DN_ALPHA; }
+            for (int i = 0; i < 8; ++i) { const f32x4 g = *(const f32x4*)(lng + 256 * i + 4 * F.lane), bb = *(const f32x4*)(lnb + 256 * i + 4 * F.lane); v[i] = v[i] * rstd * g + bb; if (isctx) *(f32x4*)(hc + 256 * i + 4 * F.lane) = v[i] * DN_ALPHA; }
         } else if (isctx) {
 #pragma unroll
-            for (int i = 0; i < 8; ++i) *(f32x4*)(hr + 256 * i + 4 * F.lane) = v[i] * DN_ALPHA;
-        } else if (F.lane == 0) *(f32x2*)(ST + (size_t)row * 2) = (f32x2){0.f, 1.f};
+            for (int i = 0; i < 8; ++i) *(f32x4*)(hc + 256 * i + 4 * F.lane) = v[i] * DN_ALPHA;
+        } else {
+#pragma unroll
+            for (int i = 0; i < 8; ++i) st_h4(hr + 256 * i + 4 * F.lane, v[i]);
+            if (F.lane == 0) *(f32x2*)(ST + (size_t)row * 2) = (f32x2){0.f, 1.f};
+        }
         if (modnext) {
             const float* sh = modnext + (size_t)mi * NMOD; const float* sc = sh + D;
 #pragma unroll
@@ -1217,7 +1048,7 @@
             const int RK = (j == 1) ? D : DFF; const bf16_t* RA = (j == 1) ? HM : PROJ; const bf16_t* RBt = (j == 1) ? (const bf16_t*)(WGT + W_O) : (const bf16_t*)(WGT + W_2) + (size_t)(j >> 1) * D * DFF;
             const int lat = (l == 1 && j >= 1); pg8::Gemm g{RK, RK, RK}; pg8::StaticOrder S; S.init(64, D / 256, F.G, (int)blockIdx.x, RA, RK, RBt, RK, RK, 1, lat ? 0 : 128);
             const float* lg_ = (s == 0) ? (const float*)(ws + WS_IDENT) : INP(I_LNG) + (size_t)(s - 1) * D; const float* lb_ = (s == 0) ? (const float*)(ws + WS_IDENT) + 2048 : INP(I_LNB) + (size_t)(s - 1) * D;
-            EpiResid E{Hbuf, MOD + (size_t)l * 5 * NMOD + (3 * j + 2) * D, lg_, lb_, (s == 0) ? INP(I_X) : nullptr};
+            EpiResid E{(_Float16*)(ws + WS_H), (float*)(ws + WS_HC), MOD + (size_t)l * 5 * NMOD + (3 * j + 2) * D, lg_, lb_, (const float*)(ws + WS_STATS)};
             pg8::gemm_phase<EpiResid, pg8::StaticOrder>(F.lds + RING_OFF, g, S, E, F.tid);
         PH_END
         PH_BEGIN
```

After: 10.15 ms. 1.03x faster.
